# Performance work log

Measured on AMD Instinct MI355X. Metric: run time of the kernel, lower is better.

## Reference

```python
"""One inference step (DEPTH layers) of a hybrid chunk-causal streaming encoder.

Layer (Hymba-style parallel head groups inside a Conformer macaron block):
  x = x + 1/2 * SwiGLU_1(RMSNorm(x))
  h = RMSNorm(x); z = h @ w_in            (single combined input projection)
      z -> [conv value | conv gate | q | k | v]
      conv group : GLU -> causal depthwise conv (31) -> LayerNorm(channels) -> swish
      attn group : GQA 8q/2kv heads, QK RMS-norm, partial rotary (first 16 of 64 dims),
                   chunk-window mask (own chunk + 2 previous chunks), learned per-head sinks
  x = x + concat(conv_out, attn_out) @ w_out   (single output projection)
  x = x + 1/2 * SwiGLU_2(RMSNorm(x))

Inputs:
  x_prompt    (BATCH, SEQ, D_MODEL)          first frames of new streams, positions 0..SEQ-1
  x_sample    (DEC_BATCH, DEC_SEQ, D_MODEL)  next frames, positions PAST_LEN..PAST_LEN+DEC_SEQ-1
  state_conv  (DEPTH, DEC_BATCH, CONV_WIDTH-1, CONV_CH)     last 30 GLU rows per stream
  cache_k_win (DEPTH, DEC_BATCH, WINDOW, N_KV_HEADS, HEAD_DIM) last 128 keys (normed, rotated)
  cache_v_win (DEPTH, DEC_BATCH, WINDOW, N_KV_HEADS, HEAD_DIM) last 128 values
  weights with a leading DEPTH axis.
Outputs (tuple):
  y_prompt          (BATCH, SEQ, D_MODEL)
  y_sample          (DEC_BATCH, DEC_SEQ, D_MODEL)
  conv_state_prompt (DEPTH, BATCH, CONV_WIDTH-1, CONV_CH)
  k_win_prompt      (DEPTH, BATCH, WINDOW, N_KV_HEADS, HEAD_DIM)
  v_win_prompt      (DEPTH, BATCH, WINDOW, N_KV_HEADS, HEAD_DIM)
  conv_state_sample (DEPTH, DEC_BATCH, CONV_WIDTH-1, CONV_CH)
  k_win_sample      (DEPTH, DEC_BATCH, WINDOW, N_KV_HEADS, HEAD_DIM)
  v_win_sample      (DEPTH, DEC_BATCH, WINDOW, N_KV_HEADS, HEAD_DIM)
"""
import jax, jax.numpy as jnp
from jax import lax

D_MODEL = 1024
BATCH = 4
SEQ = 8192
DEPTH = 1
DEC_BATCH = 32
DEC_SEQ = 16
PAST_LEN = 4096

CHUNK = 64
CONV_CH = 512
CONV_WIDTH = 31
N_HEADS = 8
N_KV_HEADS = 2
HEAD_DIM = 64
Q_PER_KV = N_HEADS // N_KV_HEADS
ATTN_WIDTH = N_HEADS * HEAD_DIM
KV_WIDTH = N_KV_HEADS * HEAD_DIM
MIX_WIDTH = CONV_CH + ATTN_WIDTH
IN_COLS = 2 * CONV_CH + ATTN_WIDTH + 2 * KV_WIDTH
SPLITS = [CONV_CH, 2 * CONV_CH, 2 * CONV_CH + ATTN_WIDTH, 2 * CONV_CH + ATTN_WIDTH + KV_WIDTH]
WINDOW = 128
WINDOW_CHUNKS = WINDOW // CHUNK
ROPE_DIM = HEAD_DIM // 4
ROPE_THETA = 500000.0
D_FF = 2816
EPS = 1e-6


def rms_norm(x, g):
    xf = x.astype(jnp.float32)
    y = xf * lax.rsqrt(jnp.mean(xf * xf, axis=-1, keepdims=True) + EPS)
    return (y * g.astype(jnp.float32)).astype(x.dtype)


def layer_norm(x, g, b):
    xf = x.astype(jnp.float32)
    mu = jnp.mean(xf, axis=-1, keepdims=True)
    xc = xf - mu
    y = xc * lax.rsqrt(jnp.mean(xc * xc, axis=-1, keepdims=True) + EPS)
    return (y * g.astype(jnp.float32) + b.astype(jnp.float32)).astype(x.dtype)


def swiglu_ffn(x, g, w_up, w_down):
    a, b = jnp.split(rms_norm(x, g) @ w_up, 2, axis=-1)
    return (jax.nn.silu(a) * b) @ w_down


def partial_rope(x, pos):
    half = ROPE_DIM // 2
    inv = jnp.power(jnp.float32(ROPE_THETA), -jnp.arange(half, dtype=jnp.float32) / half)
    ang = pos.astype(jnp.float32)[:, None] * inv[None, :]
    cos = jnp.cos(ang)[:, None, :]
    sin = jnp.sin(ang)[:, None, :]
    xf = x.astype(jnp.float32)
    x1, x2 = xf[..., :half], xf[..., half:ROPE_DIM]
    out = jnp.concatenate([x1 * cos - x2 * sin, x2 * cos + x1 * sin, xf[..., ROPE_DIM:]], axis=-1)
    return out.astype(x.dtype)


def sink_attend(q, k, v, key_valid, sinks):
    s = jnp.einsum('bnqhgd,bnkhd->bnhgqk', q, k, preferred_element_type=jnp.float32) * (HEAD_DIM ** -0.5)
    if key_valid is not None:
        s = jnp.where(key_valid[None, :, None, None, None, :], s, -jnp.inf)
    sink = jnp.broadcast_to(sinks.astype(jnp.float32).reshape(1, 1, N_KV_HEADS, Q_PER_KV, 1, 1), s.shape[:-1] + (1,))
    p = jax.nn.softmax(jnp.concatenate([s, sink], axis=-1), axis=-1)[..., :-1]
    return jnp.einsum('bnhgqk,bnkhd->bnqhgd', p.astype(v.dtype), v)


def banded_window_attention(q, k, v, sinks):
    B, T = q.shape[:2]
    n_c = T // CHUNK
    qb = q.reshape(B, n_c, CHUNK, N_KV_HEADS, Q_PER_KV, HEAD_DIM)

    def band(t):
        tc = t.reshape(B, n_c, CHUNK, N_KV_HEADS, HEAD_DIM)
        tp = jnp.pad(tc, ((0, 0), (WINDOW_CHUNKS, 0), (0, 0), (0, 0), (0, 0)))
        return jnp.concatenate([tp[:, j:j + n_c] for j in range(WINDOW_CHUNKS + 1)], axis=2)

    kb, vb = band(k), band(v)
    key_chunk = jnp.arange(n_c)[:, None] - WINDOW_CHUNKS + jnp.arange(WINDOW_CHUNKS + 1)[None, :]
    valid = jnp.repeat(key_chunk >= 0, CHUNK, axis=1)
    o = sink_attend(qb, kb, vb, valid, sinks)
    return o.reshape(B, T, ATTN_WIDTH)


def conv_tail(u_hist, w_dw, b_dw, g_cn, b_cn):
    y = lax.conv_general_dilated(u_hist, w_dw[:, None, :], window_strides=(1,), padding='VALID',
                                 dimension_numbers=('NWC', 'WIO', 'NWC'), feature_group_count=CONV_CH)
    return jax.nn.silu(layer_norm(y + b_dw, g_cn, b_cn))


def encoder_layer(x, pos, conv_prev, k_prev, v_prev, g_ff1, w_ff1_in, w_ff1_out, g_mix, w_in, g_q, g_k,
                  sinks, w_dw, b_dw, g_cn, b_cn, w_out, g_ff2, w_ff2_in, w_ff2_out):
    B, T, _ = x.shape
    x = x + 0.5 * swiglu_ffn(x, g_ff1, w_ff1_in, w_ff1_out)
    z = rms_norm(x, g_mix) @ w_in
    cv, cg, q, k, v = jnp.split(z, SPLITS, axis=-1)
    u = cv * jax.nn.sigmoid(cg)
    if conv_prev is None:
        conv_prev = jnp.zeros((B, CONV_WIDTH - 1, CONV_CH), u.dtype)
    u_hist = jnp.concatenate([conv_prev, u], axis=1)
    c_out = conv_tail(u_hist, w_dw, b_dw, g_cn, b_cn)
    new_conv = u_hist[:, -(CONV_WIDTH - 1):]
    q = partial_rope(rms_norm(q.reshape(B, T, N_HEADS, HEAD_DIM), g_q), pos)
    k = partial_rope(rms_norm(k.reshape(B, T, N_KV_HEADS, HEAD_DIM), g_k), pos)
    v = v.reshape(B, T, N_KV_HEADS, HEAD_DIM)
    if k_prev is None:
        a_out = banded_window_attention(q, k, v, sinks)
        k_all, v_all = k, v
    else:
        k_all = jnp.concatenate([k_prev, k], axis=1)
        v_all = jnp.concatenate([v_prev, v], axis=1)
        qs = q.reshape(B, 1, T, N_KV_HEADS, Q_PER_KV, HEAD_DIM)
        a_out = sink_attend(qs, k_all[:, None], v_all[:, None], None, sinks).reshape(B, T, ATTN_WIDTH)
    x = x + jnp.concatenate([c_out, a_out], axis=-1) @ w_out
    x = x + 0.5 * swiglu_ffn(x, g_ff2, w_ff2_in, w_ff2_out)
    return x, new_conv, k_all[:, -WINDOW:], v_all[:, -WINDOW:]


def setup_inputs(seed: int = 0) -> dict:
    key = jax.random.key(seed)
    ks = jax.random.split(key, 24)
    f32 = jnp.float32
    nrm = lambda k, shape, s: jax.random.normal(k, shape, f32) * s
    L = DEPTH
    return {
        "x_prompt": nrm(ks[0], (BATCH, SEQ, D_MODEL), 1.0),
        "x_sample": nrm(ks[1], (DEC_BATCH, DEC_SEQ, D_MODEL), 1.0),
        "state_conv": nrm(ks[2], (L, DEC_BATCH, CONV_WIDTH - 1, CONV_CH), 0.5),
        "cache_k_win": nrm(ks[3], (L, DEC_BATCH, WINDOW, N_KV_HEADS, HEAD_DIM), 1.0),
        "cache_v_win": nrm(ks[4], (L, DEC_BATCH, WINDOW, N_KV_HEADS, HEAD_DIM), 1.0),
        "g_ff1": 1.0 + nrm(ks[5], (L, D_MODEL), 0.02),
        "w_ff1_in": nrm(ks[6], (L, D_MODEL, 2 * D_FF), D_MODEL ** -0.5),
        "w_ff1_out": nrm(ks[7], (L, D_FF, D_MODEL), D_FF ** -0.5),
        "g_mix": 1.0 + nrm(ks[8], (L, D_MODEL), 0.02),
        "w_in": nrm(ks[9], (L, D_MODEL, IN_COLS), D_MODEL ** -0.5),
        "g_q": 1.0 + nrm(ks[10], (L, HEAD_DIM), 0.02),
        "g_k": 1.0 + nrm(ks[11], (L, HEAD_DIM), 0.02),
        "sinks": nrm(ks[12], (L, N_HEADS), 0.5),
        "w_dw": nrm(ks[13], (L, CONV_WIDTH, CONV_CH), CONV_WIDTH ** -0.5),
        "b_dw": nrm(ks[14], (L, CONV_CH), 0.02),
        "g_cn": 1.0 + nrm(ks[15], (L, CONV_CH), 0.02),
        "b_cn": nrm(ks[16], (L, CONV_CH), 0.02),
        "w_out": nrm(ks[17], (L, MIX_WIDTH, D_MODEL), MIX_WIDTH ** -0.5),
        "g_ff2": 1.0 + nrm(ks[18], (L, D_MODEL), 0.02),
        "w_ff2_in": nrm(ks[19], (L, D_MODEL, 2 * D_FF), D_MODEL ** -0.5),
        "w_ff2_out": nrm(ks[20], (L, D_FF, D_MODEL), D_FF ** -0.5),
    }


def reference(x_prompt, x_sample, state_conv, cache_k_win, cache_v_win, g_ff1, w_ff1_in, w_ff1_out,
              g_mix, w_in, g_q, g_k, sinks, w_dw, b_dw, g_cn, b_cn, w_out, g_ff2, w_ff2_in, w_ff2_out):
    pos_p = jnp.arange(x_prompt.shape[1], dtype=jnp.int32)
    pos_s = PAST_LEN + jnp.arange(x_sample.shape[1], dtype=jnp.int32)
    hp, hs = x_prompt, x_sample
    cp_l, kp_l, vp_l, cs_l, kss_l, vs_l = [], [], [], [], [], []
    for l in range(DEPTH):
        w = (g_ff1[l], w_ff1_in[l], w_ff1_out[l], g_mix[l], w_in[l], g_q[l], g_k[l], sinks[l], w_dw[l],
             b_dw[l], g_cn[l], b_cn[l], w_out[l], g_ff2[l], w_ff2_in[l], w_ff2_out[l])
        hp, cp, kp, vp = encoder_layer(hp, pos_p, None, None, None, *w)
        hs, cs, kss, vs = encoder_layer(hs, pos_s, state_conv[l], cache_k_win[l], cache_v_win[l], *w)
        cp_l.append(cp); kp_l.append(kp); vp_l.append(vp)
        cs_l.append(cs); kss_l.append(kss); vs_l.append(vs)
    conv_state_prompt = jnp.stack(cp_l)
    k_win_prompt = jnp.stack(kp_l)
    v_win_prompt = jnp.stack(vp_l)
    conv_state_sample = jnp.stack(cs_l)
    k_win_sample = jnp.stack(kss_l)
    v_win_sample = jnp.stack(vs_l)
    return (hp, hs, conv_state_prompt, k_win_prompt, v_win_prompt, conv_state_sample, k_win_sample, v_win_sample)
```

## Files before the change

### kernel.hip

```cpp
#include <hip/hip_runtime.h>
#include <cstdio>
#include <cstdint>
#include <cmath>

#define LAS __attribute__((address_space(3)))
typedef unsigned short bf16_t;
typedef short bf16x8 __attribute__((ext_vector_type(8)));
typedef float f32x4 __attribute__((ext_vector_type(4)));
typedef float f32x2 __attribute__((ext_vector_type(2)));
typedef unsigned u32x4 __attribute__((ext_vector_type(4)));
typedef unsigned u32x2 __attribute__((ext_vector_type(2)));
typedef int i32x4 __attribute__((ext_vector_type(4)));

constexpr int D = 1024, TP = 8192, NBP = 4, NBS = 32, TS = 16, MP = NBP * TP, MS = NBS * TS, M = MP + MS;
constexpr int FF = 2816, NUP = 2 * FF, NIN = 1792, CC = 512, HD = 64, PAST = 4096;
constexpr int CW = 31, HIST = CW - 1, WIN = 128;
constexpr int KSROWS = 160;
constexpr int USROWS = HIST + TS;
constexpr float EPS = 1e-6f;
constexpr float LOG2E = 1.4426950408889634f;
constexpr float QSCALE = 0.125f * LOG2E;

constexpr size_t O_YP = 0, O_YS = (size_t)MP * D, O_CSP = O_YS + (size_t)MS * D, O_KWP = O_CSP + (size_t)NBP * HIST * CC,
                 O_VWP = O_KWP + (size_t)NBP * WIN * 128, O_CSS = O_VWP + (size_t)NBP * WIN * 128, O_KWS = O_CSS + (size_t)NBS * HIST * CC,
                 O_VWS = O_KWS + (size_t)NBS * WIN * 128, O_END = O_VWS + (size_t)NBS * WIN * 128;

constexpr size_t al(size_t x) { return (x + 4095) & ~(size_t)4095; }
constexpr size_t WS_CTL = 0;
constexpr size_t WS_W1T = 1u << 20;
constexpr size_t WS_W2T = WS_W1T + al((size_t)NUP * D * 2);
constexpr size_t WS_WINT = WS_W2T + al((size_t)D * FF * 2);
constexpr size_t WS_WOT = WS_WINT + al((size_t)NIN * D * 2);
constexpr size_t WS_W3T = WS_WOT + al((size_t)D * D * 2);
constexpr size_t WS_W4T = WS_W3T + al((size_t)NUP * D * 2);
constexpr size_t WS_ROPE = WS_W4T + al((size_t)D * FF * 2);
constexpr size_t WS_SSQ0 = WS_ROPE + al((size_t)TP * 8 * 8);
constexpr size_t WS_SSQ1 = WS_SSQ0 + al((size_t)M * 16 * 4);
constexpr size_t WS_SSQ2 = WS_SSQ1 + al((size_t)M * 16 * 4);
constexpr size_t WS_KS = WS_SSQ2 + al((size_t)M * 16 * 4);
constexpr size_t WS_VTS = WS_KS + al((size_t)NBS * KSROWS * 128 * 2);
constexpr size_t WS_US = WS_VTS + al((size_t)NBS * 128 * KSROWS * 2);
constexpr size_t WS_AB = WS_US + al((size_t)NBS * USROWS * CC * 2);
constexpr size_t WS_X1 = WS_AB + al((size_t)M * D * 2);
constexpr size_t WS_ACT = WS_X1 + al((size_t)M * D * 4);
constexpr size_t WS_A8 = WS_X1;
constexpr size_t WS_W3Q = WS_A8 + al((size_t)M * D);
constexpr size_t WS_W1Q = WS_W3Q + al((size_t)NUP * D);
constexpr size_t WS_RS = WS_W1Q + al((size_t)NUP * D);
constexpr size_t WS_CS3 = WS_RS + al((size_t)M * 4);
constexpr size_t WS_CS1 = WS_CS3 + al((size_t)NUP * 4);
static_assert(WS_CS1 + (size_t)NUP * 4 <= WS_ACT, "int8 operands fit in the f32 scratch");
constexpr size_t WS_END = WS_ACT + al((size_t)M * FF * 2);
constexpr size_t WS_UP = WS_ACT;
constexpr size_t WS_Q = WS_UP + al((size_t)MP * CC * 2);
constexpr size_t WS_KP = WS_Q + al((size_t)M * 512 * 2);
constexpr size_t WS_VTP = WS_KP + al((size_t)MP * 128 * 2);
constexpr size_t WS_MIX = WS_VTP + al((size_t)MP * 128 * 2);
static_assert(WS_MIX + (size_t)M * D * 2 <= WS_END, "overlay fits");

constexpr int LDS_BYTES = 155648;
constexpr int SSQ_LDS_OFF = 131072;

__device__ __forceinline__ unsigned cvt_pk_bf16(float lo, float hi) { unsigned r; asm volatile("v_cvt_pk_bf16_f32 %0, %1, %2" : "=v"(r) : "v"(lo), "v"(hi)); return r; }
__device__ __forceinline__ float bf2f(bf16_t h) { return __uint_as_float((unsigned)h << 16); }
__device__ __forceinline__ bf16_t f2bf(float f) { return (bf16_t)(cvt_pk_bf16(f, 0.f) & 0xffffu); }
__device__ __forceinline__ float silu_f(float a) { return a * __builtin_amdgcn_rcpf(1.0f + __builtin_amdgcn_exp2f(-a * LOG2E)); }
__device__ __forceinline__ float sigmoid_f(float a) { return __builtin_amdgcn_rcpf(1.0f + __builtin_amdgcn_exp2f(-a * LOG2E)); }
__device__ __forceinline__ float sum_rows4(float x) {
    float a = x, b = x;
    asm volatile("s_nop 1\n\tv_permlane16_swap_b32 %0, %1" : "+v"(a), "+v"(b));
    float t = a + b; a = t; b = t;
    asm volatile("s_nop 1\n\tv_permlane32_swap_b32 %0, %1" : "+v"(a), "+v"(b));
    return a + b;
}
__device__ __forceinline__ float max_rows4(float x) {
    float a = x, b = x;
    asm volatile("s_nop 1\n\tv_permlane16_swap_b32 %0, %1" : "+v"(a), "+v"(b));
    float t = fmaxf(a, b); a = t; b = t;
    asm volatile("s_nop 1\n\tv_permlane32_swap_b32 %0, %1" : "+v"(a), "+v"(b));
    return fmaxf(a, b);
}
__device__ __forceinline__ float wave_sum(float v) {
#pragma unroll
    for (int o = 1; o < 64; o <<= 1) v += __shfl_xor(v, o);
    return v;
}
__device__ __forceinline__ float dpp_row_sum(float v) {
    v += __builtin_bit_cast(float, __builtin_amdgcn_update_dpp(0, __builtin_bit_cast(int, v), 0xB1, 0xF, 0xF, true));
    v += __builtin_bit_cast(float, __builtin_amdgcn_update_dpp(0, __builtin_bit_cast(int, v), 0x4E, 0xF, 0xF, true));
    v += __builtin_bit_cast(float, __builtin_amdgcn_update_dpp(0, __builtin_bit_cast(int, v), 0x124, 0xF, 0xF, true));
    v += __builtin_bit_cast(float, __builtin_amdgcn_update_dpp(0, __builtin_bit_cast(int, v), 0x128, 0xF, 0xF, true));
    return v;
}
__device__ __forceinline__ void wave_sum2(float& a, float& b) {
    a = dpp_row_sum(a); b = dpp_row_sum(b);
    a = sum_rows4(a); b = sum_rows4(b);
}
__device__ __forceinline__ float row_rstd(const float* ssq, int r) {
    const f32x4* p = (const f32x4*)(ssq + (size_t)r * 16);
    const f32x4 a = p[0], b = p[1], c = p[2], d = p[3];
    const f32x4 s = (a + b) + (c + d);
    return rsqrtf(((s.x + s.y) + (s.z + s.w)) * (1.0f / D) + EPS);
}

namespace pg8 {
constexpr int BM = 256, BK = 64, HALF = 128, HTB = HALF * BK * 2, STAGE_BYTES = 8 * HTB, NXCD = 8, WGM = 8;
__host__ __device__ __forceinline__ int lds_byte(int r, int c) { const int st = (r >> 4) * 2 + (c >> 5), rr = r & 15, cc = c & 31, ob = rr * 64 + cc * 2; return st * 1024 + (ob ^ (((ob >> 9) & 1) << 5)); }
__host__ __device__ __forceinline__ void stage_rc(int b, int& R, int& C) { const int st = b / 1024, sb = b % 1024, swz = sb ^ (((sb >> 9) & 1) << 5); R = (st >> 1) * 16 + swz / 64; C = (st & 1) * 32 + (swz % 64) / 2; }
__host__ __device__ __forceinline__ int perm32(int rho) { const int n = rho >> 4, i = rho & 15; return 8 * (i >> 2) + 4 * n + (i & 3); }

struct Unit { int pm, pn; };
struct Gemm { const bf16_t* A; const bf16_t* Bt; int M, N, K; };

struct StaticOrder {
    int nM, nN, nwg, G, c;
    __host__ __device__ void init(int M_, int N_, int G_, int c_) { nM = M_ / BM; nN = N_ / BM; nwg = nM * nN; G = G_; c = c_; }
    __host__ __device__ bool next(int i, Unit& u) const {
        const long L = (long)i * G + c; if (L >= nwg) return false;
        int wgid = (int)L; { const int q = nwg / NXCD, r = nwg % NXCD, xcd = wgid % NXCD, off = wgid / NXCD; wgid = (xcd < r ? xcd * (q + 1) : r * (q + 1) + (xcd - r) * q) + off; }
        const int nig = WGM * nN, gid = wgid / nig, fm = gid * WGM, gsz = (nM - fm) < WGM ? (nM - fm) : WGM;
        u.pm = fm + ((wgid % nig) % gsz); u.pn = (wgid % nig) / gsz; return true;
    }
    __device__ __forceinline__ void a_ready(const Unit&) const {}
    __device__ __forceinline__ void done(const Unit&) const {}
};

__device__ __forceinline__ f32x4 mma16(bf16x8 b, bf16x8 a, f32x4 c) { return __builtin_amdgcn_mfma_f32_16x16x32_bf16(b, a, c, 0, 0, 0); }
__device__ __forceinline__ i32x4 mma16(bf16x8 b, bf16x8 a, i32x4 c) { return __builtin_amdgcn_mfma_i32_16x16x64_i8(__builtin_bit_cast(i32x4, b), __builtin_bit_cast(i32x4, a), c, 0, 0, 0); }
template <bool I8> struct AccT { typedef f32x4 type; };
template <> struct AccT<true> { typedef i32x4 type; };
template <class Epi, class Sched, bool ALIGN_EPI, bool SP2, bool I8 = false>
__device__ __forceinline__ void gemm_phase(LAS unsigned char* lds, const Gemm g, const Sched& S, const Epi& E) {
    int tid = threadIdx.x; asm volatile("" : "+v"(tid));
    const int wid = __builtin_amdgcn_readfirstlane(tid >> 6), lane = tid & 63, wr = wid >> 2, wc = wid & 3, fr = lane & 15, fq = lane >> 4;
    const int K = g.K, nt = K / BK;
    unsigned voffA[2], voffB[2];
#pragma unroll
    for (int i = 0; i < 2; ++i) { int R, C; stage_rc(tid * 16 + i * 8192, R, C); const int Rb = Epi::PERM ? ((R & ~31) + perm32(R & 31)) : R;
        voffA[i] = (unsigned)(R * K + C) * 2u; voffB[i] = (unsigned)(Rb * K + C) * 2u; }
    const size_t kstep = (size_t)(BK * 2);
    const size_t hstep = (size_t)HALF * K * 2;
    const size_t tstep = 2 * hstep;
    const unsigned ldsw = (unsigned)wid * 1024u;
    const int aoff = lds_byte(wr * 64 + fr, fq * 8), boff = lds_byte(wc * 32 + fr, fq * 8);
#define PG8_SA(b, h) (((b) * 2 + (h)) * HTB)
#define PG8_SB(b, h) ((4 + (b) * 2 + (h)) * HTB)
#define PG8_STAGE(bufoff, gbase, voff) do { _Pragma("unroll") for (int _i = 0; _i < 2; ++_i) \
        __builtin_amdgcn_global_load_lds((const unsigned*)((const char*)(gbase) + (voff)[_i]), (LAS unsigned*)(lds + (bufoff) + ldsw + _i * 8192), 16, 0, 0); } while (0)
#define PG8_LDA(dst, b, h) do { _Pragma("unroll") for (int m = 0; m < 4; ++m) _Pragma("unroll") for (int k = 0; k < 2; ++k) dst[m][k] = *(const LAS bf16x8*)(lds + PG8_SA(b, h) + aoff + m * 2048 + k * 1024); } while (0)
#define PG8_LDB(dst, b, h) do { _Pragma("unroll") for (int n = 0; n < 2; ++n) _Pragma("unroll") for (int k = 0; k < 2; ++k) dst[n][k] = *(const LAS bf16x8*)(lds + PG8_SB(b, h) + boff + n * 2048 + k * 1024); } while (0)
#define PG8_MMA(ai, bj, At, Bt) do { __builtin_amdgcn_s_setprio(1); _Pragma("unroll") for (int m = 0; m < 4; ++m) _Pragma("unroll") for (int n = 0; n < 2; ++n) _Pragma("unroll") for (int k = 0; k < 2; ++k) \
        acc[ai][bj][m][n] = mma16(Bt[n][k], At[m][k], acc[ai][bj][m][n]); __builtin_amdgcn_s_setprio(0); } while (0)
#define PG8_WAIT_V(n) asm volatile("s_waitcnt vmcnt(" #n ")" ::: "memory")
#define PG8_WAIT_L(n) asm volatile("s_waitcnt lgkmcnt(" #n ")" ::: "memory")
#define PG8_BAR __builtin_amdgcn_s_barrier()
#define PG8_SCHED __builtin_amdgcn_sched_barrier(0)
    Unit cur, nxt; int ui = 0;
    if (!S.next(0, cur)) return;
    typedef typename AccT<I8>::type acc_t;
    acc_t acc[2][2][4][2];
#pragma unroll
    for (int a = 0; a < 2; ++a)
#pragma unroll
        for (int b = 0; b < 2; ++b)
#pragma unroll
            for (int m = 0; m < 4; ++m)
#pragma unroll
                for (int n = 0; n < 2; ++n) acc[a][b][m][n] = acc_t{};
    bf16x8 At[4][2], B0[2][2], B1[2][2];
    const char* cA = (const char*)g.A + (size_t)cur.pm * tstep; const char* cB = (const char*)g.Bt + (size_t)cur.pn * tstep;
    S.a_ready(cur);
    if constexpr (SP2) {
        PG8_STAGE(PG8_SB(0, 0), cB, voffB); PG8_STAGE(PG8_SB(0, 1), cB + hstep, voffB); PG8_STAGE(PG8_SA(0, 0), cA, voffA); PG8_STAGE(PG8_SA(0, 1), cA + hstep, voffA);
        if (wr == 1) PG8_BAR;
        PG8_WAIT_V(2); PG8_BAR;
        PG8_STAGE(PG8_SB(1, 0), cB + kstep, voffB); PG8_STAGE(PG8_SA(1, 0), cA + kstep, voffA); PG8_STAGE(PG8_SB(1, 1), cB + hstep + kstep, voffB);
        PG8_WAIT_V(6); PG8_BAR;
    } else {
        PG8_STAGE(PG8_SB(0, 0), cB, voffB); PG8_STAGE(PG8_SA(0, 0), cA, voffA); PG8_STAGE(PG8_SB(0, 1), cB + hstep, voffB); PG8_STAGE(PG8_SA(0, 1), cA + hstep, voffA);
        if (wr == 1) PG8_BAR;
        PG8_WAIT_V(4); PG8_BAR;
        PG8_STAGE(PG8_SB(1, 0), cB + kstep, voffB); PG8_STAGE(PG8_SA(1, 0), cA + kstep, voffA); PG8_STAGE(PG8_SB(1, 1), cB + hstep + kstep, voffB);
        PG8_WAIT_V(6); PG8_BAR;
    }
    for (;;) {
        const bool has_next = S.next(ui + 1, nxt);
        const char* nA = has_next ? (const char*)g.A + (size_t)nxt.pm * tstep : cA; const char* nB = has_next ? (const char*)g.Bt + (size_t)nxt.pn * tstep : cB;
        for (int t = 0; t < nt; t += 2) {
            const bool last = (t == nt - 2);
            const char* a1 = cA + (size_t)(t + 1) * kstep;
            const char* a2 = last ? nA : cA + (size_t)(t + 2) * kstep; const char* b2 = last ? nB : cB + (size_t)(t + 2) * kstep;
            const char* a3 = a2 + kstep; const char* b3 = b2 + kstep;
            if (last && has_next) S.a_ready(nxt);
            if (last) E.prefetch(cur, wid, lane, lds);
            if constexpr (SP2) {
            PG8_LDB(B0, 0, 0); PG8_LDB(B1, 0, 1); PG8_SCHED; PG8_LDA(At, 0, 0); PG8_STAGE(PG8_SA(1, 1), a1 + hstep, voffA);
            PG8_WAIT_V(8); PG8_WAIT_L(0); PG8_BAR; PG8_MMA(0, 0, At, B0); PG8_MMA(0, 1, At, B1); PG8_BAR; PG8_SCHED;
            PG8_LDA(At, 0, 1); PG8_STAGE(PG8_SB(0, 0), b2, voffB); PG8_STAGE(PG8_SB(0, 1), b2 + hstep, voffB); PG8_STAGE(PG8_SA(0, 0), a2, voffA);
            PG8_WAIT_V(8); PG8_WAIT_L(0); PG8_BAR; PG8_MMA(1, 0, At, B0); PG8_MMA(1, 1, At, B1); PG8_BAR; PG8_SCHED;
            PG8_LDB(B0, 1, 0); PG8_LDB(B1, 1, 1); PG8_SCHED; PG8_LDA(At, 1, 0); PG8_STAGE(PG8_SA(0, 1), a2 + hstep, voffA);
            PG8_WAIT_V(8); PG8_WAIT_L(0); PG8_BAR; PG8_MMA(0, 0, At, B0); PG8_MMA(0, 1, At, B1); PG8_BAR; PG8_SCHED;
            PG8_LDA(At, 1, 1); PG8_STAGE(PG8_SB(1, 0), b3, voffB); PG8_STAGE(PG8_SB(1, 1), b3 + hstep, voffB); PG8_STAGE(PG8_SA(1, 0), a3, voffA);
            PG8_WAIT_V(8); PG8_WAIT_L(0); PG8_BAR; PG8_MMA(1, 0, At, B0); PG8_MMA(1, 1, At, B1); PG8_BAR; PG8_SCHED;
            } else {
            PG8_LDB(B0, 0, 0); PG8_SCHED; PG8_LDA(At, 0, 0); PG8_STAGE(PG8_SA(1, 1), a1 + hstep, voffA);
            PG8_WAIT_L(8); PG8_BAR; PG8_WAIT_L(0); PG8_MMA(0, 0, At, B0); PG8_BAR; PG8_SCHED;
            PG8_LDB(B1, 0, 1); PG8_STAGE(PG8_SB(0, 0), b2, voffB);
            PG8_BAR; PG8_WAIT_L(0); PG8_MMA(0, 1, At, B1); PG8_BAR;
            PG8_LDA(At, 0, 1); PG8_STAGE(PG8_SA(0, 0), a2, voffA);
            PG8_BAR; PG8_WAIT_L(0); PG8_MMA(1, 0, At, B0); PG8_BAR; PG8_SCHED;
            PG8_STAGE(PG8_SB(0, 1), b2 + hstep, voffB);
            PG8_WAIT_V(6); PG8_BAR; PG8_MMA(1, 1, At, B1); PG8_BAR;
            PG8_LDB(B0, 1, 0); PG8_SCHED; PG8_LDA(At, 1, 0); PG8_STAGE(PG8_SA(0, 1), a2 + hstep, voffA);
            PG8_WAIT_L(8); PG8_BAR; PG8_WAIT_L(0); PG8_MMA(0, 0, At, B0); PG8_BAR; PG8_SCHED;
            PG8_LDB(B1, 1, 1); PG8_STAGE(PG8_SB(1, 0), b3, voffB);
            PG8_BAR; PG8_WAIT_L(0); PG8_MMA(0, 1, At, B1); PG8_BAR;
            PG8_LDA(At, 1, 1); PG8_STAGE(PG8_SA(1, 0), a3, voffA);
            PG8_BAR; PG8_WAIT_L(0); PG8_MMA(1, 0, At, B0); PG8_BAR; PG8_SCHED;
            PG8_STAGE(PG8_SB(1, 1), b3 + hstep, voffB);
            PG8_WAIT_V(6); PG8_BAR; PG8_MMA(1, 1, At, B1); PG8_BAR;
            }
        }
        if constexpr (ALIGN_EPI) { if (wr == 0) PG8_BAR; }
        E(acc, cur, wr, wc, fr, fq); S.done(cur);
        if (!has_next) break;
#pragma unroll
        for (int a = 0; a < 2; ++a)
#pragma unroll
            for (int b = 0; b < 2; ++b)
#pragma unroll
                for (int m = 0; m < 4; ++m)
#pragma unroll
                    for (int n = 0; n < 2; ++n) acc[a][b][m][n] = acc_t{};
        cur = nxt; cA = nA; cB = nB; ++ui;
        if constexpr (ALIGN_EPI) { if (wr == 1) PG8_BAR; }
    }
    PG8_WAIT_V(0);
    if constexpr (!ALIGN_EPI) { if (wr == 0) PG8_BAR; }
    PG8_BAR;
#undef PG8_SA
#undef PG8_SB
#undef PG8_STAGE
#undef PG8_LDA
#undef PG8_LDB
#undef PG8_MMA
#undef PG8_WAIT_V
#undef PG8_WAIT_L
#undef PG8_BAR
#undef PG8_SCHED
}
}

typedef const f32x4 (&AccRef)[2][2][4][2];
#define EPI_BIG_CALL() \
    __device__ __forceinline__ void operator()(AccRef acc, const pg8::Unit& u, int wr, int wc, int fr, int fq) const { \
        asm volatile("" : "+v"(fr), "+v"(fq));     \
        const int row0 = u.pm * 256 + wr * 64 + fr; \
        _Pragma("unroll") for (int gq = 0; gq < 8 / PF; ++gq) { \
            Pre p[PF]; \
            asm volatile("" ::: "memory"); \
            _Pragma("unroll") for (int i = 0; i < PF; ++i) { const int rg = gq * PF + i; p[i] = pre_big(row0 + (rg >> 2) * 128 + (rg & 3) * 16, u.pn, wc, fq); }     \
            asm volatile("" ::: "memory"); \
            _Pragma("unroll") for (int i = 0; i < PF; ++i) { const int rg = gq * PF + i; \
                rows(acc[rg >> 2][0][rg & 3][0], acc[rg >> 2][0][rg & 3][1], acc[rg >> 2][1][rg & 3][0], acc[rg >> 2][1][rg & 3][1], row0 + (rg >> 2) * 128 + (rg & 3) * 16, u.pn, wc, fq, p[i]); } } \
    }
__device__ __forceinline__ f32x4 ssq_quarter(const float* ssq, int r, int fq) { return *(const f32x4*)(ssq + (size_t)r * 16 + 4 * fq); }
__device__ __forceinline__ float rstd_from(const f32x4& q) {
    float s = (q.x + q.y) + (q.z + q.w);
    s = sum_rows4(s);
    return rsqrtf(s * (1.0f / D) + EPS);
}

__device__ __forceinline__ void ssq_prefetch(const float* ssq, int pm, int wid, int lane, LAS unsigned char* lds) {
#pragma unroll
    for (int i = 0; i < 2; ++i)
        __builtin_amdgcn_global_load_lds((const unsigned*)(ssq + ((size_t)pm * 256 + wid * 32 + i * 16) * 16 + lane * 4), (LAS unsigned*)(lds + SSQ_LDS_OFF + (wid * 32 + i * 16) * 64), 16, 0, 0);
}
struct EpiSwiglu {
    static constexpr bool PERM = true; static constexpr int PF = 8;
    bf16_t* O; const float* ssq; LAS unsigned char* lds;
    struct Pre { f32x4 q; };
    __device__ __forceinline__ Pre pre(int r, int pn, int wc, int fq) const { Pre p; p.q = ssq_quarter(ssq, r, fq); return p; }
    __device__ __forceinline__ Pre pre_big(int r, int pn, int wc, int fq) const { Pre p; p.q = *(const LAS f32x4*)(lds + SSQ_LDS_OFF + (r & 255) * 64 + fq * 16); return p; }
    __device__ __forceinline__ void prefetch(const pg8::Unit& u, int wid, int lane, LAS unsigned char* l) const { ssq_prefetch(ssq, u.pm, wid, lane, l); }
    __device__ __forceinline__ void rows(const f32x4& c00, const f32x4& c01, const f32x4& c10, const f32x4& c11, int r, int pn, int wc, int fq, const Pre& p) const {
        const float rs = rstd_from(p.q);
        float o[8];
#pragma unroll
        for (int j = 0; j < 4; ++j) { o[j] = silu_f(c00[j] * rs) * (c10[j] * rs); o[4 + j] = silu_f(c01[j] * rs) * (c11[j] * rs); }
        u32x4 w; w.x = cvt_pk_bf16(o[0], o[1]); w.y = cvt_pk_bf16(o[2], o[3]); w.z = cvt_pk_bf16(o[4], o[5]); w.w = cvt_pk_bf16(o[6], o[7]);
        { bf16_t* dst_ = O + (size_t)r * FF + pn * 128 + wc * 32 + 8 * fq;
          asm volatile("global_store_dwordx4 %0, %1, off sc1\n\ts_nop 1" :: "v"(dst_), "v"(w) : "memory"); }
    }
    EPI_BIG_CALL()
};

struct EpiSwigluI8 {
    static constexpr bool PERM = true;
    bf16_t* O; const float* rs; const float* cs; LAS unsigned char* lds;
    struct Pre { float sa; };
    __device__ __forceinline__ Pre pre(int r, int pn, int wc, int fq) const { Pre p; p.sa = rs[r]; return p; }
    __device__ __forceinline__ void prefetch(const pg8::Unit& u, int wid, int lane, LAS unsigned char* l) const {
        if (wid == 0) __builtin_amdgcn_global_load_lds((const unsigned*)(rs + (size_t)u.pm * 256 + lane * 4), (LAS unsigned*)(l + SSQ_LDS_OFF), 16, 0, 0);
        if (wid == 1) __builtin_amdgcn_global_load_lds((const unsigned*)(cs + (size_t)u.pn * 256 + lane * 4), (LAS unsigned*)(l + SSQ_LDS_OFF + 1024), 16, 0, 0);
    }
    __device__ __forceinline__ void emit(const f32x4& c00, const f32x4& c01, const f32x4& c10, const f32x4& c11, float sa, const f32x4& w00, const f32x4& w01, const f32x4& w10, const f32x4& w11,
                                         int r, int pn, int wc, int fq) const {
        float o[8];
#pragma unroll
        for (int j = 0; j < 4; ++j) { o[j] = silu_f(c00[j] * (sa * w00[j])) * (c10[j] * (sa * w10[j])); o[4 + j] = silu_f(c01[j] * (sa * w01[j])) * (c11[j] * (sa * w11[j])); }
        u32x4 w; w.x = cvt_pk_bf16(o[0], o[1]); w.y = cvt_pk_bf16(o[2], o[3]); w.z = cvt_pk_bf16(o[4], o[5]); w.w = cvt_pk_bf16(o[6], o[7]);
        { bf16_t* dst_ = O + (size_t)r * FF + pn * 128 + wc * 32 + 8 * fq;
          asm volatile("global_store_dwordx4 %0, %1, off sc1\n\ts_nop 1" :: "v"(dst_), "v"(w) : "memory"); }
    }
    __device__ __forceinline__ void rows(const f32x4& c00, const f32x4& c01, const f32x4& c10, const f32x4& c11, int r, int pn, int wc, int fq, const Pre& p) const {
        const float* cp = cs + (size_t)pn * 256 + wc * 32 + 8 * fq;
        emit(c00, c01, c10, c11, p.sa, *(const f32x4*)cp, *(const f32x4*)(cp + 4), *(const f32x4*)(cp + 128), *(const f32x4*)(cp + 132), r, pn, wc, fq);
    }
    template <class AccTy> __device__ __forceinline__ void operator()(const AccTy (&acc)[2][2][4][2], const pg8::Unit& u, int wr, int wc, int fr, int fq) const {
        { int l_ = threadIdx.x; asm volatile("" : "+v"(l_)); fr = l_ & 15; fq = (l_ >> 4) & 3; }
        const int row0 = u.pm * 256 + wr * 64 + fr;
        LAS const float* lr = (LAS const float*)(lds + SSQ_LDS_OFF); LAS const float* lc = lr + 256 + wc * 32 + 8 * fq;
        const f32x4 w00 = *(LAS const f32x4*)lc, w01 = *(LAS const f32x4*)(lc + 4), w10 = *(LAS const f32x4*)(lc + 128), w11 = *(LAS const f32x4*)(lc + 132);
#pragma unroll
        for (int rg = 0; rg < 8; ++rg) {
            const int ai = rg >> 2, m = rg & 3, r = row0 + ai * 128 + m * 16;
            const float sa = lr[r & 255];
            emit(__builtin_convertvector(acc[ai][0][m][0], f32x4), __builtin_convertvector(acc[ai][0][m][1], f32x4), __builtin_convertvector(acc[ai][1][m][0], f32x4), __builtin_convertvector(acc[ai][1][m][1], f32x4),
                 sa, w00, w01, w10, w11, r, u.pn, wc, fq);
        }
    }
};

template <int MODE> struct EpiResid {
    static constexpr bool PERM = true; static constexpr int PF = (MODE == 0) ? 2 : 4;
    const float* resP; const float* resS;
    float* out; bf16_t* xb; float* ssq; float scale;
    struct Pre { f32x4 r00, r01, r10, r11; u32x4 a, b; };
    __device__ __forceinline__ Pre pre(int r, int pn, int wc, int fq) const {
        Pre p; const size_t off = (size_t)r * D + pn * 256 + wc * 32 + 8 * fq;
        if (MODE == 0) { const float* rbase = (r >= MP) ? resS - (size_t)MP * D : resP;
            p.r00 = *(const f32x4*)(rbase + off); p.r01 = *(const f32x4*)(rbase + off + 4); p.r10 = *(const f32x4*)(rbase + off + 128); p.r11 = *(const f32x4*)(rbase + off + 132); }
        else { p.a = *(const u32x4*)(xb + off); p.b = *(const u32x4*)(xb + off + 128); }
        return p;
    }
    __device__ __forceinline__ Pre pre_big(int r, int pn, int wc, int fq) const { return pre(r, pn, wc, fq); }
    __device__ __forceinline__ void prefetch(const pg8::Unit&, int, int, LAS unsigned char*) const {}
    __device__ __forceinline__ void rows(const f32x4& c00, const f32x4& c01, const f32x4& c10, const f32x4& c11, int r, int pn, int wc, int fq, const Pre& p) const {
        const size_t off = (size_t)r * D + pn * 256 + wc * 32 + 8 * fq;
        f32x4 r00, r01, r10, r11;
        if (MODE == 0) { r00 = p.r00; r01 = p.r01; r10 = p.r10; r11 = p.r11; }
        else {
            const u32x4 a = p.a, b = p.b;
            r00 = (f32x4){__uint_as_float(a.x << 16), __uint_as_float(a.x & 0xffff0000u), __uint_as_float(a.y << 16), __uint_as_float(a.y & 0xffff0000u)};
            r01 = (f32x4){__uint_as_float(a.z << 16), __uint_as_float(a.z & 0xffff0000u), __uint_as_float(a.w << 16), __uint_as_float(a.w & 0xffff0000u)};
            r10 = (f32x4){__uint_as_float(b.x << 16), __uint_as_float(b.x & 0xffff0000u), __uint_as_float(b.y << 16), __uint_as_float(b.y & 0xffff0000u)};
            r11 = (f32x4){__uint_as_float(b.z << 16), __uint_as_float(b.z & 0xffff0000u), __uint_as_float(b.w << 16), __uint_as_float(b.w & 0xffff0000u)};
        }
        const f32x4 y00 = r00 + c00 * scale, y01 = r01 + c01 * scale, y10 = r10 + c10 * scale, y11 = r11 + c11 * scale;
        if (MODE == 2) {
            __builtin_nontemporal_store(y00, (f32x4*)(out + off)); __builtin_nontemporal_store(y01, (f32x4*)(out + off + 4)); __builtin_nontemporal_store(y10, (f32x4*)(out + off + 128)); __builtin_nontemporal_store(y11, (f32x4*)(out + off + 132));
        } else {
            u32x4 w0, w1;
            w0.x = cvt_pk_bf16(y00[0], y00[1]); w0.y = cvt_pk_bf16(y00[2], y00[3]); w0.z = cvt_pk_bf16(y01[0], y01[1]); w0.w = cvt_pk_bf16(y01[2], y01[3]);
            w1.x = cvt_pk_bf16(y10[0], y10[1]); w1.y = cvt_pk_bf16(y10[2], y10[3]); w1.z = cvt_pk_bf16(y11[0], y11[1]); w1.w = cvt_pk_bf16(y11[2], y11[3]);
            *(u32x4*)(xb + off) = w0; *(u32x4*)(xb + off + 128) = w1;
            float ss = (y00[0] * y00[0] + y00[1] * y00[1]) + (y00[2] * y00[2] + y00[3] * y00[3]) + (y01[0] * y01[0] + y01[1] * y01[1]) + (y01[2] * y01[2] + y01[3] * y01[3])
                     + (y10[0] * y10[0] + y10[1] * y10[1]) + (y10[2] * y10[2] + y10[3] * y10[3]) + (y11[0] * y11[0] + y11[1] * y11[1]) + (y11[2] * y11[2] + y11[3] * y11[3]);
            ss = sum_rows4(ss);
            if (fq == 0) ssq[(size_t)r * 16 + pn * 4 + wc] = ss;
        }
    }
    EPI_BIG_CALL()
};

struct EpiInProj {
    static constexpr bool PERM = true; static constexpr int PF = 1;
    unsigned char* ws; const float* gq; const float* gk; float* out; LAS unsigned char* lds;
    struct Pre { f32x4 q; };
    __device__ __forceinline__ Pre pre(int r, int pn, int wc, int fq) const { Pre p; p.q = ssq_quarter((const float*)(ws + WS_SSQ1), r, fq); return p; }
    __device__ __forceinline__ Pre pre_big(int r, int pn, int wc, int fq) const { Pre p; p.q = *(const LAS f32x4*)(lds + SSQ_LDS_OFF + (r & 255) * 64 + fq * 16); return p; }
    __device__ __forceinline__ void prefetch(const pg8::Unit& u, int wid, int lane, LAS unsigned char* l) const { ssq_prefetch((const float*)(ws + WS_SSQ1), u.pm, wid, lane, l); }
    __device__ __forceinline__ void rows(const f32x4& c00, const f32x4& c01, const f32x4& c10, const f32x4& c11, int r, int pn, int wc, int fq, const Pre& p) const {
        const bool sample = r >= MP;
        int b, t, pos;
        if (sample) { const int rr = r - MP; b = rr >> 4; t = rr & 15; pos = PAST + t; } else { b = r >> 13; t = r & (TP - 1); pos = t; }
        const float rs = rstd_from(p.q);
        if (pn < 4) {
            const int ch0 = pn * 128 + wc * 32 + 8 * fq;
            float o[8];
#pragma unroll
            for (int j = 0; j < 4; ++j) { o[j] = (c00[j] * rs) * sigmoid_f(c10[j] * rs); o[4 + j] = (c01[j] * rs) * sigmoid_f(c11[j] * rs); }
            u32x4 w; w.x = cvt_pk_bf16(o[0], o[1]); w.y = cvt_pk_bf16(o[2], o[3]); w.z = cvt_pk_bf16(o[4], o[5]); w.w = cvt_pk_bf16(o[6], o[7]);
            bf16_t* ud = sample ? (bf16_t*)(ws + WS_US) + ((size_t)(b * USROWS + HIST + t)) * CC + ch0 : (bf16_t*)(ws + WS_UP) + (size_t)r * CC + ch0;
            *(u32x4*)ud = w;
            float* dst = nullptr;
            if (sample) dst = out + O_CSS + ((size_t)(b * HIST + (HIST - TS) + t)) * CC + ch0;
            else if (t >= TP - HIST) dst = out + O_CSP + ((size_t)(b * HIST + (t - (TP - HIST)))) * CC + ch0;
            if (dst) { *(f32x4*)dst = (f32x4){o[0], o[1], o[2], o[3]}; *(f32x4*)(dst + 4) = (f32x4){o[4], o[5], o[6], o[7]}; }
        } else if (pn < 6 || wc < 2) {
            const bool isq = pn < 6;
            const int h = isq ? (pn - 4) * 4 + wc : wc;
            const float* gg = isq ? gq : gk;
            const f32x4 g00 = *(const f32x4*)(gg + 8 * fq), g01 = *(const f32x4*)(gg + 8 * fq + 4), g10 = *(const f32x4*)(gg + 32 + 8 * fq), g11 = *(const f32x4*)(gg + 32 + 8 * fq + 4);
            const float osc = isq ? QSCALE : 1.0f;
            f32x4 v00 = c00 * rs, v01 = c01 * rs, v10 = c10 * rs, v11 = c11 * rs;
            float ss = (v00[0] * v00[0] + v00[1] * v00[1]) + (v00[2] * v00[2] + v00[3] * v00[3]) + (v01[0] * v01[0] + v01[1] * v01[1]) + (v01[2] * v01[2] + v01[3] * v01[3])
                     + (v10[0] * v10[0] + v10[1] * v10[1]) + (v10[2] * v10[2] + v10[3] * v10[3]) + (v11[0] * v11[0] + v11[1] * v11[1]) + (v11[2] * v11[2] + v11[3] * v11[3]);
            ss = sum_rows4(ss);
            const float hn = rsqrtf(ss * (1.0f / HD) + EPS);
            v00 = v00 * hn * g00; v01 = v01 * hn * g01; v10 = v10 * hn * g10; v11 = v11 * hn * g11;
            f32x4 p0, p1;
#pragma unroll
            for (int j = 0; j < 4; ++j) { p0[j] = __shfl_xor(v00[j], 16); p1[j] = __shfl_xor(v01[j], 16); }
            if (fq < 2) {
                const f32x2* rp = (const f32x2*)(ws + WS_ROPE) + (size_t)pos * 8;
                const float sg = (fq == 0) ? -1.0f : 1.0f;
#pragma unroll
                for (int j = 0; j < 4; ++j) {
                    const f32x2 cs0 = rp[j], cs1 = rp[4 + j];
                    v00[j] = v00[j] * cs0.x + sg * p0[j] * cs0.y;
                    v01[j] = v01[j] * cs1.x + sg * p1[j] * cs1.y;
                }
            }
            u32x4 w0, w1;
            w0.x = cvt_pk_bf16(v00[0] * osc, v00[1] * osc); w0.y = cvt_pk_bf16(v00[2] * osc, v00[3] * osc); w0.z = cvt_pk_bf16(v01[0] * osc, v01[1] * osc); w0.w = cvt_pk_bf16(v01[2] * osc, v01[3] * osc);
            w1.x = cvt_pk_bf16(v10[0] * osc, v10[1] * osc); w1.y = cvt_pk_bf16(v10[2] * osc, v10[3] * osc); w1.z = cvt_pk_bf16(v11[0] * osc, v11[1] * osc); w1.w = cvt_pk_bf16(v11[2] * osc, v11[3] * osc);
            if (isq) {
                bf16_t* dst = (bf16_t*)(ws + WS_Q) + (size_t)r * 512 + h * 64 + 8 * fq;
                *(u32x4*)dst = w0; *(u32x4*)(dst + 32) = w1;
            } else {
                bf16_t* dst = sample ? (bf16_t*)(ws + WS_KS) + ((size_t)(b * KSROWS + WIN + t)) * 128 + h * 64 + 8 * fq : (bf16_t*)(ws + WS_KP) + (size_t)r * 128 + h * 64 + 8 * fq;
                *(u32x4*)dst = w0; *(u32x4*)(dst + 32) = w1;
                float* od = nullptr;
                if (sample) od = out + O_KWS + ((size_t)((b * WIN + (WIN - TS) + t) * 2 + h)) * 64 + 8 * fq;
                else if (t >= TP - WIN) od = out + O_KWP + ((size_t)((b * WIN + (t - (TP - WIN))) * 2 + h)) * 64 + 8 * fq;
                if (od) { *(f32x4*)od = v00; *(f32x4*)(od + 4) = v01; *(f32x4*)(od + 32) = v10; *(f32x4*)(od + 36) = v11; }
            }
        } else {
            const int kh = wc - 2;
            const f32x4 v00 = c00 * rs, v01 = c01 * rs, v10 = c10 * rs, v11 = c11 * rs;
            bf16_t* vt; size_t vs;
            if (sample) { vt = (bf16_t*)(ws + WS_VTS) + ((size_t)((b * 2 + kh) * 64)) * KSROWS + WIN + t; vs = KSROWS; }
            else { vt = (bf16_t*)(ws + WS_VTP) + ((size_t)((b * 2 + kh) * (TP / 64) + (t >> 6))) * 4096 + (t & 63); vs = 64; }
#pragma unroll
            for (int j = 0; j < 4; ++j) {
                vt[(size_t)(8 * fq + j) * vs] = f2bf(v00[j]); vt[(size_t)(8 * fq + 4 + j) * vs] = f2bf(v01[j]);
                vt[(size_t)(32 + 8 * fq + j) * vs] = f2bf(v10[j]); vt[(size_t)(32 + 8 * fq + 4 + j) * vs] = f2bf(v11[j]);
            }
            float* od = nullptr;
            if (sample) od = out + O_VWS + ((size_t)((b * WIN + (WIN - TS) + t) * 2 + kh)) * 64 + 8 * fq;
            else if (t >= TP - WIN) od = out + O_VWP + ((size_t)((b * WIN + (t - (TP - WIN))) * 2 + kh)) * 64 + 8 * fq;
            if (od) { *(f32x4*)od = v00; *(f32x4*)(od + 4) = v01; *(f32x4*)(od + 32) = v10; *(f32x4*)(od + 36) = v11; }
        }
    }
    EPI_BIG_CALL()
};

template <int KS, int MT, bool I8, class Epi>
__device__ __forceinline__ void small_gemm(const bf16_t* A, const bf16_t* Bt, int N, int K, const Epi& E, LAS unsigned char* lds, int bid, int G, int wave, int lane, int wpc_in = 0) {
    constexpr int MTN = MS / (16 * MT);
    const int NT = MTN * (N / 256) * 4, NI = NT * KS, wpc = wpc_in ? wpc_in : (NI + G - 1) / G, nb = K / 64;
    asm volatile("" : "+v"(lane));
    const int fr = lane & 15, g = lane >> 4;
    for (int i0 = 0; i0 < wpc; i0 += 8) {
        const int i = i0 + wave, item = bid * wpc + i;
        const bool active = (i < wpc) && (item < NI);
        const int t = active ? item / KS : 0, ksl = item % KS;
        const int mt = t % MTN, nq = t / MTN, pn = nq >> 2, wc = nq & 3;
        const int r = MP + mt * (16 * MT) + fr;
        typedef typename pg8::AccT<I8>::type acc_t;
        acc_t acc[MT][2][2];
#pragma unroll
        for (int mi = 0; mi < MT; ++mi)
#pragma unroll
            for (int bj = 0; bj < 2; ++bj)
#pragma unroll
                for (int n = 0; n < 2; ++n) acc[mi][bj][n] = acc_t{};
        if (active) {
            const int b0 = (nb * ksl) / KS, b1 = (nb * (ksl + 1)) / KS;
            const bf16_t* ap = A + (size_t)r * K + g * 8;
            const bf16_t* bp = Bt + (size_t)(pn * 256 + wc * 32 + 8 * (fr >> 2) + (fr & 3)) * K + g * 8;
            bf16x8 afA[2][MT], bfA[2][2][2], afB[2][MT], bfB[2][2][2];
#define SG_LOAD(af, bf, kb) do { const int k0_ = (kb) * 64; _Pragma("unroll") for (int s_ = 0; s_ < 2; ++s_) { \
            _Pragma("unroll") for (int mi = 0; mi < MT; ++mi) af[s_][mi] = *(const bf16x8*)(ap + (size_t)(16 * mi) * K + k0_ + s_ * 32); \
            _Pragma("unroll") for (int bj = 0; bj < 2; ++bj) _Pragma("unroll") for (int n = 0; n < 2; ++n) bf[s_][bj][n] = *(const bf16x8*)(bp + (size_t)(4 * n + 128 * bj) * K + k0_ + s_ * 32); } } while (0)
#define SG_MMA(af, bf) do { _Pragma("unroll") for (int s_ = 0; s_ < 2; ++s_) _Pragma("unroll") for (int bj = 0; bj < 2; ++bj) _Pragma("unroll") for (int n = 0; n < 2; ++n) { \
            _Pragma("unroll") for (int mi = 0; mi < MT; ++mi) acc[mi][bj][n] = pg8::mma16(bf[s_][bj][n], af[s_][mi], acc[mi][bj][n]); } } while (0)
            SG_LOAD(afA, bfA, b0);
            for (int kb = b0; kb < b1; kb += 2) {
                const int kb1 = (kb + 1 < b1) ? kb + 1 : b1 - 1, kb2 = (kb + 2 < b1) ? kb + 2 : b1 - 1;
                __builtin_amdgcn_sched_barrier(0);
                SG_LOAD(afB, bfB, kb1);
                __builtin_amdgcn_sched_barrier(0);
                SG_MMA(afA, bfA);
                __builtin_amdgcn_sched_barrier(0);
                SG_LOAD(afA, bfA, kb2);
                __builtin_amdgcn_sched_barrier(0);
                if (kb + 1 < b1) SG_MMA(afB, bfB);
            }
#undef SG_LOAD
#undef SG_MMA
        }
        if constexpr (KS > 1) {
            static_assert(KS == 1 || KS == 8, "KS: 1 or 8 (all eight waves of the workgroup on one tile)");
            LAS acc_t* red = (LAS acc_t*)lds;
            if (ksl != 0) {
#pragma unroll
                for (int mi = 0; mi < MT; ++mi)
#pragma unroll
                    for (int bj = 0; bj < 2; ++bj)
#pragma unroll
                        for (int n = 0; n < 2; ++n) red[(ksl - 1) * (MT * 256) + ((mi * 2 + bj) * 2 + n) * 64 + lane] = acc[mi][bj][n];
            }
            __syncthreads();
            if (ksl == 0) {
#pragma unroll
                for (int q = 0; q < KS - 1; ++q)
#pragma unroll
                    for (int mi = 0; mi < MT; ++mi)
#pragma unroll
                        for (int bj = 0; bj < 2; ++bj)
#pragma unroll
                            for (int n = 0; n < 2; ++n) acc[mi][bj][n] += red[q * (MT * 256) + ((mi * 2 + bj) * 2 + n) * 64 + lane];
            }
            __syncthreads();
        }
        if (active && ksl == 0) {
#pragma unroll
            for (int mi = 0; mi < MT; ++mi) { const typename Epi::Pre p = E.pre(r + 16 * mi, pn, wc, g);
                E.rows(__builtin_convertvector(acc[mi][0][0], f32x4), __builtin_convertvector(acc[mi][0][1], f32x4), __builtin_convertvector(acc[mi][1][0], f32x4), __builtin_convertvector(acc[mi][1][1], f32x4), r + 16 * mi, pn, wc, g, p); }
        }
    }
}

struct TItem { const float* W; const float* g; bf16_t* WT; int Nsrc, srccol0, K, destrow0, k0; };
__device__ __forceinline__ void p0_tload(const TItem& t, float (&v)[32], int lane) {
#pragma unroll
    for (int i = 0; i < 32; ++i) { const int kk = 2 * i + (lane >> 5); v[i] = t.W[(size_t)(t.k0 + kk) * t.Nsrc + t.srccol0 + (lane & 31)]; }
}
__device__ __forceinline__ void p0_tfinish(const TItem& t, const float (&v)[32], LAS float* scr, int lane) {
#pragma unroll
    for (int i = 0; i < 32; ++i) { const int kk = 2 * i + (lane >> 5); scr[kk * 33 + (lane & 31)] = v[i]; }
    asm volatile("s_waitcnt lgkmcnt(0)" ::: "memory");
    const int c = lane & 7;
    f32x4 g0 = (f32x4){1.f, 1.f, 1.f, 1.f}, g1 = g0;
    if (t.g) { g0 = *(const f32x4*)(t.g + t.k0 + 8 * c); g1 = *(const f32x4*)(t.g + t.k0 + 8 * c + 4); }
#pragma unroll
    for (int j = 0; j < 4; ++j) { const int n = (lane >> 3) + 8 * j; const LAS float* sp = scr + (8 * c) * 33 + n;
        u32x4 o; o.x = cvt_pk_bf16(sp[0 * 33] * g0.x, sp[1 * 33] * g0.y); o.y = cvt_pk_bf16(sp[2 * 33] * g0.z, sp[3 * 33] * g0.w); o.z = cvt_pk_bf16(sp[4 * 33] * g1.x, sp[5 * 33] * g1.y); o.w = cvt_pk_bf16(sp[6 * 33] * g1.z, sp[7 * 33] * g1.w);
        *(u32x4*)(t.WT + (size_t)(t.destrow0 + n) * t.K + t.k0 + 8 * c) = o; }
    asm volatile("s_waitcnt lgkmcnt(0)" ::: "memory");
}
__device__ __forceinline__ int src_up(int nb) { const int pn = nb >> 3, p0 = (nb & 7) * 32, bj = p0 >> 7; return bj * FF + pn * 128 + (p0 & 127); }
__device__ __forceinline__ int src_in(int nb) {
    const int pn = nb >> 3, p0 = (nb & 7) * 32, bj = p0 >> 7, wc = (p0 & 127) >> 5;
    if (pn < 4) return bj * CC + pn * 128 + wc * 32;
    if (pn < 6) return 1024 + ((pn - 4) * 4 + wc) * 64 + bj * 32;
    return (wc < 2) ? 1536 + wc * 64 + bj * 32 : 1664 + (wc - 2) * 64 + bj * 32;
}

struct Args { const float* in[21]; float* out; unsigned char* ws; float inv[8]; };

constexpr int I_UP = (D / 64) * (NUP / 32), I_DN = (FF / 64) * (D / 32), I_IN = (D / 64) * (NIN / 32), I_O = (D / 64) * (D / 32);
constexpr int NITEMS = 2 * I_UP + 2 * I_DN + I_IN + I_O;
constexpr int NITEMS_EARLY = I_UP + I_DN + I_IN + I_O;
__device__ __forceinline__ TItem p0_decode(const Args& a, int it) {
    unsigned char* ws = a.ws; int r = it < NITEMS ? it : NITEMS - 1; TItem t;
    if (r < I_UP) { const int nblk = NUP / 32, kb = r / nblk, nb = r % nblk; t = TItem{a.in[6], a.in[5], (bf16_t*)(ws + WS_W1T), NUP, src_up(nb), D, nb * 32, kb * 64}; return t; } r -= I_UP;
    if (r < I_DN) { const int nblk = D / 32, kb = r / nblk, nb = r % nblk; t = TItem{a.in[7], nullptr, (bf16_t*)(ws + WS_W2T), D, nb * 32, FF, nb * 32, kb * 64}; return t; } r -= I_DN;
    if (r < I_IN) { const int nblk = NIN / 32, kb = r / nblk, nb = r % nblk; t = TItem{a.in[9], a.in[8], (bf16_t*)(ws + WS_WINT), NIN, src_in(nb), D, nb * 32, kb * 64}; return t; } r -= I_IN;
    if (r < I_O) { const int nblk = D / 32, kb = r / nblk, nb = r % nblk; t = TItem{a.in[17], nullptr, (bf16_t*)(ws + WS_WOT), D, nb * 32, D, nb * 32, kb * 64}; return t; } r -= I_O;
    if (r < I_UP) { const int nblk = NUP / 32, kb = r / nblk, nb = r % nblk; t = TItem{a.in[19], a.in[18], (bf16_t*)(ws + WS_W3T), NUP, src_up(nb), D, nb * 32, kb * 64}; return t; } r -= I_UP;
    { const int nblk = D / 32, kb = r / nblk, nb = r % nblk; t = TItem{a.in[20], nullptr, (bf16_t*)(ws + WS_W4T), D, nb * 32, FF, nb * 32, kb * 64}; return t; }
}
__device__ __forceinline__ void weights_convert(const Args& a, LAS unsigned char* lds, int it0, int it1, int gw, int NGW, int wave, int lane) {
    LAS float* scr = (LAS float*)(lds + wave * 16896);
    for (int it = it0 + gw; it < it1; it += 2 * NGW) {
        const TItem t0 = p0_decode(a, it), t1 = p0_decode(a, it + NGW < it1 ? it + NGW : it);
        float v0[32], v1[32];
        p0_tload(t0, v0, lane); p0_tload(t1, v1, lane);
        p0_tfinish(t0, v0, scr, lane);
        if (it + NGW < it1) p0_tfinish(t1, v1, scr + 64 * 33, lane);
    }
}


__device__ __forceinline__ void w8_strip(const float* W, const float* g, signed char* Wq, float* cs, int nb, LAS unsigned char* lds, int wave, int lane) {
    LAS float* scr = (LAS float*)(lds + wave * 16896);
    LAS float* red = (LAS float*)(lds + 139264);
    const int src0 = src_up(nb), k0 = 128 * wave, c = lane & 7;
    TItem t0{W, nullptr, nullptr, NUP, src0, D, 0, k0}, t1{W, nullptr, nullptr, NUP, src0, D, 0, k0 + 64};
    float v0[32], v1[32];
    p0_tload(t0, v0, lane); p0_tload(t1, v1, lane);
#pragma unroll
    for (int i = 0; i < 32; ++i) { const int kk = 2 * i + (lane >> 5); scr[kk * 33 + (lane & 31)] = v0[i]; scr[64 * 33 + kk * 33 + (lane & 31)] = v1[i]; }
    asm volatile("s_waitcnt lgkmcnt(0)" ::: "memory");
    float val[2][4][8]; float mx[4];
#pragma unroll
    for (int h = 0; h < 2; ++h) { const f32x4 ga = *(const f32x4*)(g + k0 + 64 * h + 8 * c), gb = *(const f32x4*)(g + k0 + 64 * h + 8 * c + 4);
#pragma unroll
        for (int j = 0; j < 4; ++j) { const LAS float* sp = scr + h * (64 * 33) + (8 * c) * 33 + (lane >> 3) + 8 * j;
#pragma unroll
            for (int i = 0; i < 8; ++i) val[h][j][i] = sp[i * 33] * (i < 4 ? ga[i] : gb[i - 4]); } }
#pragma unroll
    for (int j = 0; j < 4; ++j) { float m = 0.f;
#pragma unroll
        for (int h = 0; h < 2; ++h)
#pragma unroll
            for (int i = 0; i < 8; ++i) m = fmaxf(m, fabsf(val[h][j][i]));
        m = fmaxf(m, __shfl_xor(m, 1)); m = fmaxf(m, __shfl_xor(m, 2)); m = fmaxf(m, __shfl_xor(m, 4));
        mx[j] = m; }
    if (c == 0) {
#pragma unroll
        for (int j = 0; j < 4; ++j) red[wave * 32 + (lane >> 3) + 8 * j] = mx[j]; }
    __syncthreads();
#pragma unroll
    for (int j = 0; j < 4; ++j) { float m = 0.f;
#pragma unroll
        for (int w = 0; w < 8; ++w) m = fmaxf(m, red[w * 32 + (lane >> 3) + 8 * j]);
        mx[j] = m; }
#pragma unroll
    for (int j = 0; j < 4; ++j) { const int n = (lane >> 3) + 8 * j; const float inv = mx[j] > 0.f ? 127.0f / mx[j] : 0.f;
        if (wave == 0 && c == 0) cs[nb * 32 + n] = mx[j] > 0.f ? mx[j] * (1.0f / 127.0f) : 1.0f;
#pragma unroll
        for (int h = 0; h < 2; ++h) { unsigned lo = 0u, hi = 0u;
#pragma unroll
            for (int i = 0; i < 4; ++i) { lo |= ((unsigned)(int)rintf(val[h][j][i] * inv) & 0xffu) << (8 * i); hi |= ((unsigned)(int)rintf(val[h][j][4 + i] * inv) & 0xffu) << (8 * i); }
            *(u32x2*)(Wq + (size_t)(nb * 32 + n) * D + k0 + 64 * h + 8 * c) = (u32x2){lo, hi}; } }
    __syncthreads();
}
template <int NR> __device__ __forceinline__ void q8_rows(unsigned char* ws, const float* ssq, int m0, int lane) {
    const bf16_t* AB = (const bf16_t*)(ws + WS_AB); signed char* A8 = (signed char*)(ws + WS_A8); float* RS = (float*)(ws + WS_RS);
    u32x4 xa[NR], xb[NR]; float sq[NR];
#pragma unroll
    for (int q = 0; q < NR; ++q) { const bf16_t* row = AB + (size_t)(m0 + q) * D; xa[q] = *(const u32x4*)(row + 8 * lane); xb[q] = *(const u32x4*)(row + 512 + 8 * lane); sq[q] = lane < 16 ? ssq[(size_t)(m0 + q) * 16 + lane] : 0.f; }
#pragma unroll
    for (int q = 0; q < NR; ++q) {
        float s = dpp_row_sum(sq[q]); s = __builtin_bit_cast(float, __builtin_amdgcn_readfirstlane(__builtin_bit_cast(int, s)));
        const float rstd = rsqrtf(s * (1.0f / D) + EPS);
        float v[16];
#pragma unroll
        for (int i = 0; i < 4; ++i) { const unsigned a = xa[q][i], b = xb[q][i];
            v[2 * i] = __uint_as_float(a << 16) * rstd; v[2 * i + 1] = __uint_as_float(a & 0xffff0000u) * rstd; v[8 + 2 * i] = __uint_as_float(b << 16) * rstd; v[8 + 2 * i + 1] = __uint_as_float(b & 0xffff0000u) * rstd; }
        float m = 0.f;
#pragma unroll
        for (int i = 0; i < 16; ++i) m = fmaxf(m, fabsf(v[i]));
        m = fmaxf(m, __shfl_xor(m, 1)); m = fmaxf(m, __shfl_xor(m, 2)); m = fmaxf(m, __shfl_xor(m, 4)); m = fmaxf(m, __shfl_xor(m, 8)); m = max_rows4(m);
        const float inv = m > 0.f ? 127.0f / m : 0.f;
        unsigned p[4];
#pragma unroll
        for (int i = 0; i < 4; ++i) { unsigned w = 0u;
#pragma unroll
            for (int e = 0; e < 4; ++e) w |= ((unsigned)(int)rintf(v[4 * i + e] * inv) & 0xffu) << (8 * e);
            p[i] = w; }
        signed char* orow = A8 + (size_t)(m0 + q) * D;
        *(u32x2*)(orow + 8 * lane) = (u32x2){p[0], p[1]}; *(u32x2*)(orow + 512 + 8 * lane) = (u32x2){p[2], p[3]};
        if (lane == 0) RS[m0 + q] = m > 0.f ? m * (1.0f / 127.0f) : 1.0f;
    }
}
template <int NR> __device__ __forceinline__ void x_rows(const Args& a, int m0, int lane) {
    bf16_t* AB = (bf16_t*)(a.ws + WS_AB); float* ssq0 = (float*)(a.ws + WS_SSQ0);
    f32x4 v[NR][4];
#pragma unroll
    for (int q = 0; q < NR; ++q) { const int m = m0 + q;
        const float* xrow = (m < MP) ? a.in[0] + (size_t)m * D : a.in[1] + (size_t)(m - MP) * D;
        const f32x4* xr = (const f32x4*)xrow + lane;
#pragma unroll
        for (int j = 0; j < 4; ++j) v[q][j] = xr[64 * j]; }
    float t[NR + 1];
#pragma unroll
    for (int q = 0; q < NR; ++q) { float s = 0.f;
#pragma unroll
        for (int j = 0; j < 4; ++j) s += (v[q][j].x * v[q][j].x + v[q][j].y * v[q][j].y) + (v[q][j].z * v[q][j].z + v[q][j].w * v[q][j].w);
        t[q] = s; }
    t[NR] = 0.f;
#pragma unroll
    for (int q = 0; q < NR; q += 2) wave_sum2(t[q], t[q + 1]);
#pragma unroll
    for (int q = 0; q < NR; ++q) { const int m = m0 + q;
        u32x2* o8 = (u32x2*)(AB + (size_t)m * D) + lane;
#pragma unroll
        for (int j = 0; j < 4; ++j) { u32x2 w; w.x = cvt_pk_bf16(v[q][j].x, v[q][j].y); w.y = cvt_pk_bf16(v[q][j].z, v[q][j].w); o8[64 * j] = w; }
        if (lane < 16) ssq0[(size_t)m * 16 + lane] = (lane == 0) ? t[q] : 0.f; }
}

template <int NR> __device__ __forceinline__ void xq8_rows(const Args& a, int m0, int lane) {
    signed char* A8 = (signed char*)(a.ws + WS_A8); float* RS = (float*)(a.ws + WS_RS);
    f32x4 v[NR][4];
#pragma unroll
    for (int q = 0; q < NR; ++q) { const int m = m0 + q;
        const float* xrow = (m < MP) ? a.in[0] + (size_t)m * D : a.in[1] + (size_t)(m - MP) * D;
        const f32x4* xr = (const f32x4*)xrow + lane;
#pragma unroll
        for (int j = 0; j < 4; ++j) v[q][j] = xr[64 * j]; }
    float t[NR + 1], mxv[NR + 1];
#pragma unroll
    for (int q = 0; q < NR; ++q) { float s = 0.f, m = 0.f;
#pragma unroll
        for (int j = 0; j < 4; ++j) { s += (v[q][j].x * v[q][j].x + v[q][j].y * v[q][j].y) + (v[q][j].z * v[q][j].z + v[q][j].w * v[q][j].w);
            m = fmaxf(fmaxf(m, fmaxf(fabsf(v[q][j].x), fabsf(v[q][j].y))), fmaxf(fabsf(v[q][j].z), fabsf(v[q][j].w))); }
        t[q] = s; mxv[q] = m; }
    t[NR] = 0.f;
#pragma unroll
    for (int q = 0; q < NR; q += 2) wave_sum2(t[q], t[q + 1]);
#pragma unroll
    for (int q = 0; q < NR; ++q) { const int m = m0 + q;
        float mx = mxv[q]; mx = fmaxf(mx, __shfl_xor(mx, 1)); mx = fmaxf(mx, __shfl_xor(mx, 2)); mx = fmaxf(mx, __shfl_xor(mx, 4)); mx = fmaxf(mx, __shfl_xor(mx, 8)); mx = max_rows4(mx);
        const float rstd = rsqrtf(t[q] * (1.0f / D) + EPS), inv = mx > 0.f ? 127.0f / mx : 0.f;
        unsigned* o4 = (unsigned*)(A8 + (size_t)m * D) + lane;
#pragma unroll
        for (int j = 0; j < 4; ++j) { const f32x4 x4 = v[q][j];
            o4[64 * j] = ((unsigned)(int)rintf(x4.x * inv) & 0xffu) | (((unsigned)(int)rintf(x4.y * inv) & 0xffu) << 8) | (((unsigned)(int)rintf(x4.z * inv) & 0xffu) << 16) | (((unsigned)(int)rintf(x4.w * inv) & 0xffu) << 24); }
        if (lane == 0) RS[m] = mx > 0.f ? mx * rstd * (1.0f / 127.0f) : 1.0f; }
}

__device__ __forceinline__ void p0_prologue(const Args& a, LAS unsigned char* lds) {
    int tid = threadIdx.x; asm volatile("" : "+v"(tid));
    const int lane = tid & 63, wave = tid >> 6;
    const int gw = blockIdx.x * 8 + wave, NGW = gridDim.x * 8;
    unsigned char* ws = a.ws;
    for (int nb = blockIdx.x; nb < NUP / 32; nb += gridDim.x) w8_strip(a.in[6], a.in[5], (signed char*)(ws + WS_W1Q), (float*)(ws + WS_CS1), nb, lds, wave, lane);
    { const int nsw = (NUP / 32) * 8, gwr = gw >= nsw ? gw - nsw : gw + NGW - nsw;
      weights_convert(a, lds, I_UP, NITEMS_EARLY, NGW > nsw ? gwr : gw, NGW, wave, lane); }
    for (int m0 = gw * 8; m0 < MP; m0 += NGW * 8) xq8_rows<8>(a, m0, lane);
    for (int m = MP + gw; m < M; m += NGW) xq8_rows<1>(a, m, lane);
    const int gt = blockIdx.x * 512 + tid, NGT = gridDim.x * 512;
    f32x2* rope = (f32x2*)(ws + WS_ROPE);
    for (int i = gt; i < TP * 8; i += NGT) {
        const int pos = i >> 3, k = i & 7;
        const float ang = (float)pos * a.inv[k];
        const double rev = (double)ang * 0.15915494309189535;
        const float fr = (float)(rev - rint(rev));
        rope[i] = (f32x2){__builtin_amdgcn_cosf(fr), __builtin_amdgcn_sinf(fr)};
    }
    bf16_t* KS = (bf16_t*)(ws + WS_KS); bf16_t* VTS = (bf16_t*)(ws + WS_VTS); bf16_t* US = (bf16_t*)(ws + WS_US);
    for (int i = gt; i < NBS * WIN * 128; i += NGT) {
        const int c = i & 127, row = (i >> 7) & (WIN - 1), b = i >> 14;
        const float kv = a.in[3][i], vv = a.in[4][i];
        KS[((size_t)(b * KSROWS + row)) * 128 + c] = f2bf(kv);
        VTS[((size_t)(b * 128 + c)) * KSROWS + row] = f2bf(vv);
        if (row >= TS) { a.out[O_KWS + ((size_t)(b * WIN + row - TS)) * 128 + c] = kv; a.out[O_VWS + ((size_t)(b * WIN + row - TS)) * 128 + c] = vv; }
    }
    for (int i = gt; i < NBS * 128 * 16; i += NGT) { const int k = i & 15, rowd = i >> 4; VTS[(size_t)rowd * KSROWS + WIN + TS + k] = 0; }
    for (int i = gt; i < NBS * HIST * CC; i += NGT) {
        const int c = i & (CC - 1), row = (i >> 9) % HIST, b = (i >> 9) / HIST;
        const float uv = a.in[2][i];
        US[((size_t)(b * USROWS + row)) * CC + c] = f2bf(uv);
        if (row >= TS) a.out[O_CSS + ((size_t)(b * HIST + row - TS)) * CC + c] = uv;
    }
}

constexpr int ATT_VT_OFF = 192 * 128, ATT_VT_STRIDE = 400, ATT_BUF = ATT_VT_OFF + 64 * ATT_VT_STRIDE;
constexpr int ATT_UNITS_P = NBP * (TP / 64) * 2, ATT_UNITS = ATT_UNITS_P + NBS * 2;
constexpr int CONV_UNITS = MP / 16 + NBS;

struct AttUnit { const bf16_t* kb; const bf16_t* vt; int nkt; bool sample; };
__device__ __forceinline__ AttUnit att_decode(unsigned char* ws, int unit) {
    AttUnit u;
    if (unit < ATT_UNITS_P) { const int kh = unit & 1, c = (unit >> 1) & 127, b = unit >> 8, cs = c >= 2 ? c - 2 : 0;
        u.nkt = (c - cs + 1) * 4; u.sample = false;
        u.kb = (const bf16_t*)(ws + WS_KP) + ((size_t)(b * TP + cs * 64)) * 128 + kh * 64;
        u.vt = (const bf16_t*)(ws + WS_VTP) + ((size_t)((b * 2 + kh) * (TP / 64) + cs)) * 4096; }
    else { const int p = unit - ATT_UNITS_P, b = p >> 1, kh = p & 1;
        u.nkt = 9; u.sample = true;
        u.kb = (const bf16_t*)(ws + WS_KS) + ((size_t)(b * KSROWS)) * 128 + kh * 64;
        u.vt = (const bf16_t*)(ws + WS_VTS) + ((size_t)((b * 2 + kh) * 64)) * KSROWS; }
    return u;
}
__device__ __forceinline__ void att_stage_load(const AttUnit& u, int tid, u32x4 (&kp)[3], u32x4 (&vp)[3]) {
    const int nk = u.nkt * 16;
#pragma unroll
    for (int i = 0; i < 3; ++i) {
        const int p = tid + 512 * i; int row = p >> 3; const int ch = p & 7; row = row < nk ? row : nk - 1;
        kp[i] = *(const u32x4*)(u.kb + (size_t)row * 128 + ch * 8);
        if (u.sample) { int pp = p < 1280 ? p : 1279; const int d = pp / 20, q = pp - d * 20; vp[i] = *(const u32x4*)(u.vt + (size_t)d * KSROWS + q * 8); }
        else { const int jmax = (u.nkt >> 2) - 1, j = i < jmax ? i : jmax; vp[i] = *(const u32x4*)(u.vt + (size_t)j * 4096 + (p & 511) * 8); }
    }
}
__device__ __forceinline__ void att_stage_write(const AttUnit& u, int tid, LAS unsigned char* buf, const u32x4 (&kp)[3], const u32x4 (&vp)[3]) {
    const int nk = u.nkt * 16;
#pragma unroll
    for (int i = 0; i < 3; ++i) {
        const int p = tid + 512 * i; int row = p >> 3; const int ch = p & 7; row = row < nk ? row : nk - 1;
        *(LAS u32x4*)(buf + row * 128 + ((ch ^ ((row >> 1) & 7)) << 4)) = kp[i];
        if (u.sample) { int pp = p < 1280 ? p : 1279; const int d = pp / 20, q = pp - d * 20; *(LAS u32x4*)(buf + ATT_VT_OFF + d * ATT_VT_STRIDE + q * 16) = vp[i]; }
        else { const int jmax = (u.nkt >> 2) - 1, j = i < jmax ? i : jmax; const int d = (p & 511) >> 3, q = p & 7; *(LAS u32x4*)(buf + ATT_VT_OFF + d * ATT_VT_STRIDE + j * 128 + q * 16) = vp[i]; }
    }
}
__device__ __forceinline__ void attn_compute(const bf16x8 (&qf)[2][2], LAS const unsigned char* buf, int nkt, float sink0, float sink1, bf16_t* o0, bf16_t* o1, int lane) {
    const int fr = lane & 15, g = lane >> 4;
    f32x4 S[2][12];
    const float NEG = -INFINITY;
#pragma unroll
    for (int kt = 0; kt < 12; ++kt) {
        const int ktc = kt < nkt ? kt : nkt - 1, row = ktc * 16 + fr, sw = (row >> 1) & 7;
        const bf16x8 k0 = *(LAS const bf16x8*)(buf + row * 128 + ((g ^ sw) << 4)), k1 = *(LAS const bf16x8*)(buf + row * 128 + (((g + 4) ^ sw) << 4));
        const bool ok = kt < nkt;
#pragma unroll
        for (int qt = 0; qt < 2; ++qt) {
            f32x4 c = (f32x4){0.f, 0.f, 0.f, 0.f};
            c = __builtin_amdgcn_mfma_f32_16x16x32_bf16(k0, qf[qt][0], c, 0, 0, 0);
            c = __builtin_amdgcn_mfma_f32_16x16x32_bf16(k1, qf[qt][1], c, 0, 0, 0);
            S[qt][kt] = ok ? c : (f32x4){NEG, NEG, NEG, NEG};
        }
    }
    bf16x8 pf[2][6]; float linv[2];
#pragma unroll
    for (int qt = 0; qt < 2; ++qt) {
        const float sink = qt ? sink1 : sink0;
        float mx = sink;
#pragma unroll
        for (int kt = 0; kt < 12; ++kt) mx = fmaxf(mx, fmaxf(fmaxf(S[qt][kt][0], S[qt][kt][1]), fmaxf(S[qt][kt][2], S[qt][kt][3])));
        mx = max_rows4(mx);
        float l = 0.f;
#pragma unroll
        for (int kt = 0; kt < 12; ++kt) {
#pragma unroll
            for (int j = 0; j < 4; ++j) { const float p = __builtin_amdgcn_exp2f(S[qt][kt][j] - mx); S[qt][kt][j] = p; l += p; }
        }
        l = sum_rows4(l);
        l += __builtin_amdgcn_exp2f(sink - mx);
        linv[qt] = 1.0f / l;
#pragma unroll
        for (int kk = 0; kk < 6; ++kk) {
            u32x4 w; w.x = cvt_pk_bf16(S[qt][2 * kk][0], S[qt][2 * kk][1]); w.y = cvt_pk_bf16(S[qt][2 * kk][2], S[qt][2 * kk][3]);
            w.z = cvt_pk_bf16(S[qt][2 * kk + 1][0], S[qt][2 * kk + 1][1]); w.w = cvt_pk_bf16(S[qt][2 * kk + 1][2], S[qt][2 * kk + 1][3]);
            pf[qt][kk] = __builtin_bit_cast(bf16x8, w);
        }
    }
    f32x4 O[2][4];
    const int kkmax = (nkt - 1) >> 1;
    LAS const unsigned char* vb = buf + ATT_VT_OFF + fr * ATT_VT_STRIDE + g * 8;
#pragma unroll
    for (int dt = 0; dt < 4; ++dt) {
        O[0][dt] = (f32x4){0.f, 0.f, 0.f, 0.f}; O[1][dt] = (f32x4){0.f, 0.f, 0.f, 0.f};
#pragma unroll
        for (int kk = 0; kk < 6; ++kk) {
            const int kkc = kk < kkmax ? kk : kkmax;
            const u32x2 a0 = *(LAS const u32x2*)(vb + dt * 16 * ATT_VT_STRIDE + kkc * 64), a1 = *(LAS const u32x2*)(vb + dt * 16 * ATT_VT_STRIDE + kkc * 64 + 32);
            u32x4 aw; aw.x = a0.x; aw.y = a0.y; aw.z = a1.x; aw.w = a1.y;
            const bf16x8 af = __builtin_bit_cast(bf16x8, aw);
            O[0][dt] = __builtin_amdgcn_mfma_f32_16x16x32_bf16(af, pf[0][kk], O[0][dt], 0, 0, 0);
            O[1][dt] = __builtin_amdgcn_mfma_f32_16x16x32_bf16(af, pf[1][kk], O[1][dt], 0, 0, 0);
        }
    }
#pragma unroll
    for (int qt = 0; qt < 2; ++qt) {
        bf16_t* ob = (qt ? o1 : o0) + (size_t)fr * D + 4 * g;
#pragma unroll
        for (int dt = 0; dt < 4; ++dt) {
            const f32x4 v = O[qt][dt] * linv[qt];
            u32x2 w; w.x = cvt_pk_bf16(v[0], v[1]); w.y = cvt_pk_bf16(v[2], v[3]);
            *(u32x2*)(ob + dt * 16) = w;
        }
    }
}

__device__ __forceinline__ void attn_phase(const Args& a, LAS unsigned char* lds, int tid, int first, int G) {
    asm volatile("" : "+v"(tid));
    unsigned char* ws = a.ws;
    const int lane = tid & 63, wave = __builtin_amdgcn_readfirstlane(tid >> 6), fr = lane & 15, g = lane >> 4;
    const bf16_t* Q = (const bf16_t*)(ws + WS_Q); bf16_t* MIX = (bf16_t*)(ws + WS_MIX);
    const float* sinks = a.in[12];
    if (first >= ATT_UNITS) return;
    AttUnit cur = att_decode(ws, first);
    u32x4 kp[3], vp[3];
    att_stage_load(cur, tid, kp, vp);
    int par = 0;
    for (int unit = first; unit < ATT_UNITS; unit += G, par ^= 1) {
        LAS unsigned char* buf = lds + par * ATT_BUF;
        att_stage_write(cur, tid, buf, kp, vp);
        const bf16_t* q0; const bf16_t* q1; bf16_t* o0; bf16_t* o1; float sk0, sk1; bool work;
        if (!cur.sample) { const int kh = unit & 1, c = (unit >> 1) & 127, b = unit >> 8, h = kh * 4 + (wave >> 1), tok0 = c * 64 + (wave & 1) * 32;
            q0 = Q + ((size_t)(b * TP + tok0)) * 512 + h * 64; q1 = q0 + 16 * 512;
            o0 = MIX + ((size_t)(b * TP + tok0)) * D + 512 + h * 64; o1 = o0 + 16 * D; sk0 = sk1 = sinks[h] * LOG2E; work = true; }
        else { const int p = unit - ATT_UNITS_P, b = p >> 1, kh = p & 1, h0 = kh * 4 + (wave & 1) * 2;
            q0 = Q + ((size_t)(MP + b * TS)) * 512 + h0 * 64; q1 = q0 + 64;
            o0 = MIX + ((size_t)(MP + b * TS)) * D + 512 + h0 * 64; o1 = o0 + 64; sk0 = sinks[h0] * LOG2E; sk1 = sinks[h0 + 1] * LOG2E; work = wave < 2; }
        bf16x8 qf[2][2];
        qf[0][0] = *(const bf16x8*)(q0 + fr * 512 + g * 8); qf[0][1] = *(const bf16x8*)(q0 + fr * 512 + 32 + g * 8);
        qf[1][0] = *(const bf16x8*)(q1 + fr * 512 + g * 8); qf[1][1] = *(const bf16x8*)(q1 + fr * 512 + 32 + g * 8);
        const int nkt = cur.nkt;
        __syncthreads();
        const int nu = unit + G < ATT_UNITS ? unit + G : unit;
        cur = att_decode(ws, nu);
        att_stage_load(cur, tid, kp, vp);
        if (work) attn_compute(qf, buf, nkt, sk0, sk1, o0, o1, lane);
    }
    __syncthreads();
}

struct ConvUnit { const bf16_t* ub; int jmin; size_t orow; };
__device__ __forceinline__ ConvUnit conv_decode(unsigned char* ws, int cu, int ch) {
    ConvUnit u;
    if (cu < MP / 16) { const int b = cu >> 9, t0 = (cu & 511) * 16; u.ub = (const bf16_t*)(ws + WS_UP) + ((size_t)(b * TP) + t0 - HIST) * CC + ch; u.jmin = HIST - t0; u.orow = (size_t)b * TP + t0; }
    else { const int b = cu - MP / 16; u.ub = (const bf16_t*)(ws + WS_US) + ((size_t)(b * USROWS)) * CC + ch; u.jmin = 0; u.orow = (size_t)MP + b * TS; }
    return u;
}
__device__ __forceinline__ void conv_phase(const Args& a, LAS unsigned char* lds, int tid, int first, int G) {
    asm volatile("" : "+v"(tid));
    unsigned char* ws = a.ws;
    const int ch = tid, wave = tid >> 6, lane = tid & 63;
    if (first >= CONV_UNITS) return;
    const float* wdw = a.in[13] + ch;
    float w[CW];
#pragma unroll
    for (int j = 0; j < CW; ++j) w[j] = wdw[j * CC];
    const float bias = a.in[14][ch];
    const f32x4 gc0 = *(const f32x4*)(a.in[15] + 4 * lane), gc1 = *(const f32x4*)(a.in[15] + 256 + 4 * lane);
    const f32x4 bc0 = *(const f32x4*)(a.in[16] + 4 * lane), bc1 = *(const f32x4*)(a.in[16] + 256 + 4 * lane);
    ConvUnit cur = conv_decode(ws, first, ch);
    bf16_t xr[HIST + 16];
#pragma unroll
    for (int j = 0; j < HIST + 16; ++j) { const int jc = j > cur.jmin ? j : cur.jmin; xr[j] = cur.ub[(size_t)jc * CC]; }
    int par = 0;
    for (int cu = first; cu < CONV_UNITS; cu += G, par ^= 1) {
        const int jmin = cur.jmin; const size_t orow = cur.orow;
        float acc[16];
#pragma unroll
        for (int i = 0; i < 16; ++i) acc[i] = bias;
#pragma unroll
        for (int j = 0; j < HIST + 16; ++j) {
            const float xv = (j >= jmin) ? bf2f(xr[j]) : 0.f;
#pragma unroll
            for (int i = 0; i < 16; ++i) { if (j - i >= 0 && j - i < CW) acc[i] += xv * w[j - i]; }
        }
        __builtin_amdgcn_sched_barrier(0);
        { const int nu = cu + G < CONV_UNITS ? cu + G : cu;
          cur = conv_decode(ws, nu, ch);
#pragma unroll
          for (int j = 0; j < HIST + 16; ++j) { const int jc = j > cur.jmin ? j : cur.jmin; xr[j] = cur.ub[(size_t)jc * CC]; } }
        __builtin_amdgcn_sched_barrier(0);
        LAS float* yb = (LAS float*)lds + par * (16 * CC);
#pragma unroll
        for (int i = 0; i < 16; ++i) yb[i * CC + ch] = acc[i];
        __syncthreads();
        bf16_t* MIX = (bf16_t*)(ws + WS_MIX) + orow * D;
        {
            const int tok = 2 * wave;
            f32x4 v0 = *(const LAS f32x4*)(yb + tok * CC + 4 * lane), v1 = *(const LAS f32x4*)(yb + tok * CC + 256 + 4 * lane);
            f32x4 z0 = *(const LAS f32x4*)(yb + (tok + 1) * CC + 4 * lane), z1 = *(const LAS f32x4*)(yb + (tok + 1) * CC + 256 + 4 * lane);
            float sa = (v0[0] + v0[1]) + (v0[2] + v0[3]) + (v1[0] + v1[1]) + (v1[2] + v1[3]);
            float sb = (z0[0] + z0[1]) + (z0[2] + z0[3]) + (z1[0] + z1[1]) + (z1[2] + z1[3]);
            wave_sum2(sa, sb);
            const float ma = sa * (1.0f / CC), mb = sb * (1.0f / CC);
            v0 = v0 - ma; v1 = v1 - ma; z0 = z0 - mb; z1 = z1 - mb;
            float qa = (v0[0] * v0[0] + v0[1] * v0[1]) + (v0[2] * v0[2] + v0[3] * v0[3]) + (v1[0] * v1[0] + v1[1] * v1[1]) + (v1[2] * v1[2] + v1[3] * v1[3]);
            float qb = (z0[0] * z0[0] + z0[1] * z0[1]) + (z0[2] * z0[2] + z0[3] * z0[3]) + (z1[0] * z1[0] + z1[1] * z1[1]) + (z1[2] * z1[2] + z1[3] * z1[3]);
            wave_sum2(qa, qb);
            const float ra = rsqrtf(qa * (1.0f / CC) + EPS), rb = rsqrtf(qb * (1.0f / CC) + EPS);
            v0 = v0 * ra * gc0 + bc0; v1 = v1 * ra * gc1 + bc1; z0 = z0 * rb * gc0 + bc0; z1 = z1 * rb * gc1 + bc1;
            u32x2 o0, o1, p0, p1;
            o0.x = cvt_pk_bf16(silu_f(v0[0]), silu_f(v0[1])); o0.y = cvt_pk_bf16(silu_f(v0[2]), silu_f(v0[3]));
            o1.x = cvt_pk_bf16(silu_f(v1[0]), silu_f(v1[1])); o1.y = cvt_pk_bf16(silu_f(v1[2]), silu_f(v1[3]));
            p0.x = cvt_pk_bf16(silu_f(z0[0]), silu_f(z0[1])); p0.y = cvt_pk_bf16(silu_f(z0[2]), silu_f(z0[3]));
            p1.x = cvt_pk_bf16(silu_f(z1[0]), silu_f(z1[1])); p1.y = cvt_pk_bf16(silu_f(z1[2]), silu_f(z1[3]));
            *(u32x2*)(MIX + (size_t)tok * D + 4 * lane) = o0; *(u32x2*)(MIX + (size_t)tok * D + 256 + 4 * lane) = o1;
            *(u32x2*)(MIX + (size_t)(tok + 1) * D + 4 * lane) = p0; *(u32x2*)(MIX + (size_t)(tok + 1) * D + 256 + 4 * lane) = p1;
        }
    }
    __syncthreads();
}

#define XB_TMO      128
#define XB_XCNT(j)  (256  + 64 * (j))
#define XB_XSUB(j)  (1280 + 64 * (j))
#define XB_XGEN(j)  (2304 + 64 * (j))
#define XB_TOP      3328
#define XB_TOPGEN   3392
#define XCD_BAR_WORDS 3456
#define XB_SPIN_CAP (1u << 18)
__device__ __forceinline__ unsigned xb_ld(unsigned* p)              { return __hip_atomic_load(p, __ATOMIC_RELAXED, __HIP_MEMORY_SCOPE_AGENT); }
__device__ __forceinline__ unsigned xb_add(unsigned* p, unsigned v) { return __hip_atomic_fetch_add(p, v, __ATOMIC_RELAXED, __HIP_MEMORY_SCOPE_AGENT); }
__device__ __forceinline__ unsigned xb_xcc_id() { return (unsigned)__builtin_amdgcn_s_getreg((3 << 11) | 20) & 0xFu; }
#define XB_SPIN(cond, bar) do { unsigned _sp = 0; while (cond) { __builtin_amdgcn_s_sleep(1); \
    if ((++_sp & 255u) == 0u) { if (xb_ld(&(bar)[XB_TMO])) break; if (_sp > XB_SPIN_CAP) { atomicAdd(&(bar)[XB_TMO], 1u); break; } } } } while (0)
struct XcdBarrier { unsigned* bar; unsigned x; volatile LAS unsigned* st; };
__device__ __forceinline__ XcdBarrier xcd_barrier_post(unsigned* bar, volatile LAS unsigned* st) {
    XcdBarrier b; b.bar = bar; b.x = xb_xcc_id(); b.st = st;
    if (threadIdx.x == 0) (void)xb_add(&bar[XB_XCNT(b.x)], 1u);
    return b;
}
__device__ __forceinline__ void xcd_barrier_complete(unsigned* bar, unsigned x, unsigned& nloc, unsigned& nx) {
    const unsigned G = gridDim.x * gridDim.y * gridDim.z;
    unsigned sum, cnt, mine, sp = 0u;
    for (;;) {
        sum = 0u; cnt = 0u; mine = 0u;
#pragma unroll
        for (unsigned j = 0; j < 16; ++j) { const unsigned c = xb_ld(&bar[XB_XCNT(j)]); sum += c; cnt += (c > 0u) ? 1u : 0u; mine = (j == x) ? c : mine; }
        if (sum == G) break;
        __builtin_amdgcn_s_sleep(1);
        if ((++sp & 255u) == 0u) { if (xb_ld(&bar[XB_TMO])) break; if (sp > XB_SPIN_CAP) { atomicAdd(&bar[XB_TMO], 1u); break; } }
    }
    nloc = mine > 0u ? mine : 1u; nx = cnt > 0u ? cnt : 1u;
}
__device__ __forceinline__ void xcd_barrier(const XcdBarrier& b) {
    asm volatile("s_waitcnt vmcnt(0)" ::: "memory");
    __syncthreads();
    if (threadIdx.x == 0) {
        unsigned* bar = b.bar;
        __builtin_amdgcn_s_waitcnt(0);
        unsigned nloc = b.st[0], nx = b.st[1];
        if (nloc == 0u) { xcd_barrier_complete(bar, b.x, nloc, nx); b.st[0] = nloc; b.st[1] = nx; }
        const unsigned old = xb_add(&bar[XB_XSUB(b.x)], 1u);
        const unsigned gen = old / nloc;
        if (old + 1u == (gen + 1u) * nloc) {
            __builtin_amdgcn_fence(__ATOMIC_RELEASE, "agent");
            asm volatile("s_waitcnt vmcnt(0)" ::: "memory");
            const unsigned og = xb_add(&bar[XB_TOP], 1u);
            const unsigned tg = og / nx;
            if (og + 1u == (tg + 1u) * nx) xb_add(&bar[XB_TOPGEN], 1u);
            else XB_SPIN(xb_ld(&bar[XB_TOPGEN]) == tg, bar);
            __builtin_amdgcn_fence(__ATOMIC_ACQUIRE, "agent");
            xb_add(&bar[XB_XGEN(b.x)], 1u);
            asm volatile("s_waitcnt vmcnt(0)" ::: "memory");
        } else {
            XB_SPIN(xb_ld(&bar[XB_XGEN(b.x)]) == gen, bar);
            __builtin_amdgcn_fence(__ATOMIC_ACQUIRE, "agent");
            asm volatile("s_waitcnt vmcnt(0)" ::: "memory");
        }
    }
    __syncthreads();
}
constexpr int MISC_OFF = 151552;
constexpr size_t CTL_ZERO_BYTES = 65536;
constexpr int CW_BAR = 4096;

__global__ void __launch_bounds__(512, 2) hymba_fwd(Args a) {
    extern __shared__ __attribute__((aligned(16))) unsigned char lds_raw[];
    LAS unsigned char* lds = (LAS unsigned char*)lds_raw;
    unsigned char* ws = a.ws;
    const int tid = threadIdx.x, lane = tid & 63, wave = __builtin_amdgcn_readfirstlane(tid >> 6);
    const int G = gridDim.x, bid = blockIdx.x;
    for (int u = tid; u < (LDS_BYTES - MISC_OFF) / 4; u += 512) ((LAS unsigned*)(lds + MISC_OFF))[u] = 0u;
    __syncthreads();
    const XcdBarrier bar = xcd_barrier_post((unsigned*)ws + CW_BAR, (volatile LAS unsigned*)(lds + MISC_OFF) + 8);
#define GRID_BAR() xcd_barrier(bar)

    bf16_t* AB = (bf16_t*)(ws + WS_AB); bf16_t* ACT = (bf16_t*)(ws + WS_ACT);
    float* ssq0 = (float*)(ws + WS_SSQ0); float* ssq1 = (float*)(ws + WS_SSQ1); float* ssq2 = (float*)(ws + WS_SSQ2);

#ifndef PROBE_DUP
#define PROBE_DUP -1
#endif
#ifndef PHASE_MASK
#define PHASE_MASK 0xff
#endif
#define REPS(k) if (PHASE_MASK & (1 << (k))) for (int rep_ = 0; rep_ < ((PROBE_DUP == (k)) ? 2 : 1); ++rep_)
    REPS(0) { p0_prologue(a, lds); GRID_BAR(); }
    REPS(1) {
    { pg8::Gemm g{(const bf16_t*)(ws + WS_A8), (const bf16_t*)(ws + WS_W1Q), MP, NUP, D / 2}; pg8::StaticOrder S; S.init(MP, NUP, G, bid);
      EpiSwigluI8 E{ACT, (const float*)(ws + WS_RS), (const float*)(ws + WS_CS1), lds};
      for (int pass = 0; pass < 2; ++pass) { if (((pass ^ (bid >> 6)) & 1) == 0) { pg8::gemm_phase<EpiSwigluI8, pg8::StaticOrder, true, true, true>(lds, g, S, E); } else { small_gemm<1, 4, true>((const bf16_t*)(ws + WS_A8), (const bf16_t*)(ws + WS_W1Q), NUP, D / 2, E, lds, bid, G, wave, lane); } } }
    GRID_BAR(); }
    REPS(2) {
    { pg8::Gemm g{ACT, (const bf16_t*)(ws + WS_W2T), MP, D, FF}; pg8::StaticOrder S; S.init(MP, D, G, bid);
      EpiResid<0> E{a.in[0], a.in[1], nullptr, AB, ssq1, 0.5f};
      for (int pass = 0; pass < 2; ++pass) { if (((pass ^ (bid >> 6)) & 1) == 0) { pg8::gemm_phase<EpiResid<0>, pg8::StaticOrder, true, true>(lds, g, S, E); } else { small_gemm<8, 2, false>(ACT, (const bf16_t*)(ws + WS_W2T), D, FF, E, lds, bid, G, wave, lane); } } }
    GRID_BAR(); }
    REPS(3) {
    { pg8::Gemm g{AB, (const bf16_t*)(ws + WS_WINT), MP, NIN, D}; pg8::StaticOrder S; S.init(MP, NIN, G, bid);
      EpiInProj E{ws, a.in[10], a.in[11], a.out, lds};
      pg8::gemm_phase<EpiInProj, pg8::StaticOrder, true, true>(lds, g, S, E);
      small_gemm<1, 4, false>(AB, (const bf16_t*)(ws + WS_WINT), NIN, D, E, lds, G - 1 - bid, G, wave, lane, 2);
      if (rep_ == 0 && bid >= G / 2) { int ln = lane; asm volatile("" : "+v"(ln));
        weights_convert(a, lds, NITEMS_EARLY + I_UP, NITEMS, (bid - G / 2) * 8 + wave, (G - G / 2) * 8, wave, ln);
        __syncthreads();
        for (int nb = bid - G / 2; nb < NUP / 32; nb += G - G / 2) w8_strip(a.in[19], a.in[18], (signed char*)(ws + WS_W3Q), (float*)(ws + WS_CS3), nb, lds, wave, ln); } }
    GRID_BAR(); }
    REPS(4) {
#ifndef PROBE_P4SUB
#define PROBE_P4SUB 0
#endif
    if (!(rep_ == 1 && PROBE_P4SUB == 2)) attn_phase(a, lds, tid, bid, G);
    if (!(rep_ == 1 && PROBE_P4SUB == 1)) conv_phase(a, lds, tid, G - 1 - bid, G);
    GRID_BAR(); }
    REPS(5) {
    { pg8::Gemm g{(const bf16_t*)(ws + WS_MIX), (const bf16_t*)(ws + WS_WOT), MP, D, D}; pg8::StaticOrder S; S.init(MP, D, G, bid);
      EpiResid<1> E{nullptr, nullptr, nullptr, AB, ssq2, 1.0f};
      for (int pass = 0; pass < 2; ++pass) { if (((pass ^ (bid >> 6)) & 1) == 0) { pg8::gemm_phase<EpiResid<1>, pg8::StaticOrder, true, true>(lds, g, S, E); } else { small_gemm<8, 2, false>((const bf16_t*)(ws + WS_MIX), (const bf16_t*)(ws + WS_WOT), D, D, E, lds, bid, G, wave, lane); } } }
    GRID_BAR(); }
    { const int gw = bid * 8 + wave, NGW = G * 8; int ln = lane; asm volatile("" : "+v"(ln));
      for (int m0 = gw * 4; m0 < M; m0 += NGW * 4) q8_rows<4>(ws, ssq2, m0, ln);
      GRID_BAR(); }
    REPS(6) {
    { pg8::Gemm g{(const bf16_t*)(ws + WS_A8), (const bf16_t*)(ws + WS_W3Q), MP, NUP, D / 2}; pg8::StaticOrder S; S.init(MP, NUP, G, bid);
      EpiSwigluI8 E{ACT, (const float*)(ws + WS_RS), (const float*)(ws + WS_CS3), lds};
      for (int pass = 0; pass < 2; ++pass) { if (((pass ^ (bid >> 6)) & 1) == 0) { pg8::gemm_phase<EpiSwigluI8, pg8::StaticOrder, true, true, true>(lds, g, S, E); } else { small_gemm<1, 4, true>((const bf16_t*)(ws + WS_A8), (const bf16_t*)(ws + WS_W3Q), NUP, D / 2, E, lds, bid, G, wave, lane); } } }
    GRID_BAR(); }
    REPS(7) { pg8::Gemm g{ACT, (const bf16_t*)(ws + WS_W4T), MP, D, FF}; pg8::StaticOrder S; S.init(MP, D, G, bid);
      EpiResid<2> E{nullptr, nullptr, a.out, AB, nullptr, 0.5f};
      for (int pass = 0; pass < 2; ++pass) { if (((pass ^ (bid >> 6)) & 1) == 0) { pg8::gemm_phase<EpiResid<2>, pg8::StaticOrder, true, true>(lds, g, S, E); } else { small_gemm<8, 2, false>(ACT, (const bf16_t*)(ws + WS_W4T), D, FF, E, lds, bid, G, wave, lane); } } }
}

extern "C" void kernel_launch(void* const* d_in, const int* in_sizes, int n_in, void* d_out, int out_size, void* d_ws, size_t ws_size, hipStream_t stream) {
    static int grid = 0;
    if (grid == 0) {
        if (n_in != 21 || (size_t)out_size != O_END || ws_size < WS_END) { fprintf(stderr, "kernel_launch: unexpected shapes: n_in %d out %d ws %zu (need %zu)\n", n_in, out_size, ws_size, (size_t)WS_END); grid = -1; return; }
        int dev = 0, cus = 0, per_cu = 0;
        (void)hipGetDevice(&dev);
        (void)hipDeviceGetAttribute(&cus, hipDeviceAttributeMultiprocessorCount, dev);
        if (cus != 256) fprintf(stderr, "kernel_launch: note: built for a 256-CU device (one workgroup per CU), this device reports %d\n", cus);
        if (hipFuncSetAttribute((const void*)hymba_fwd, hipFuncAttributeMaxDynamicSharedMemorySize, LDS_BYTES) != hipSuccess) { fprintf(stderr, "kernel_launch: hipFuncSetAttribute failed\n"); grid = -1; return; }
        if (hipOccupancyMaxActiveBlocksPerMultiprocessor(&per_cu, (const void*)hymba_fwd, 512, LDS_BYTES) != hipSuccess || per_cu < 1) { fprintf(stderr, "kernel_launch: occupancy query failed (%d)\n", per_cu); grid = -1; (void)hipGetLastError(); return; }
        grid = cus;
    }
    if (grid < 0) return;
    Args a{};
    for (int i = 0; i < 21; ++i) a.in[i] = (const float*)d_in[i];
    a.out = (float*)d_out; a.ws = (unsigned char*)d_ws;
    for (int i = 0; i < 8; ++i) a.inv[i] = powf(500000.0f, -(float)i / 8.0f);
    if (hipMemsetAsync(d_ws, 0, CTL_ZERO_BYTES, stream) != hipSuccess) { fprintf(stderr, "kernel_launch: memset failed\n"); return; }
    hipLaunchKernelGGL(hymba_fwd, dim3(grid), dim3(512), LDS_BYTES, stream, a);
    const hipError_t e = hipPeekAtLastError();
    if (e != hipSuccess) fprintf(stderr, "kernel_launch: launch failed: %s (grid %d)\n", hipGetErrorString(e), grid);
}
```

Before: 1.176 ms.

## Use buffer-load-to-LDS staging and overlap next tile prefetch with GEMM epilogue

The GEMM staging path now uses buffer_load...lds through inline asm with 32-bit SGPR offsets in place of global_load_lds with 64-bit pointers. Epilogues now declare a per-type NST count, which lets the first k-iteration of the next tile relax its vmcnt wait and issue one extra A-stage early, so the epilogue's own loads overlap with the next tile's prefetch. Lane and tid are recomputed via mbcnt and Args are reloaded per phase, which is meant to cut VGPR and SGPR pressure. The risk is subtle wait-count hazards in the relaxed first iteration and reliance on fragile inline asm.

```diff
diff --git a/kernel.hip b/kernel.hip
--- a/kernel.hip
+++ b/kernel.hip
@@ -80,10 +80,15 @@
     asm volatile("s_nop 1\n\tv_permlane32_swap_b32 %0, %1" : "+v"(a), "+v"(b));
     return fmaxf(a, b);
 }
-__device__ __forceinline__ float wave_sum(float v) {
-#pragma unroll
-    for (int o = 1; o < 64; o <<= 1) v += __shfl_xor(v, o);
+__device__ __forceinline__ float dpp_max8(float v) {
+    v = fmaxf(v, __builtin_bit_cast(float, __builtin_amdgcn_update_dpp(0, __builtin_bit_cast(int, v), 0xB1, 0xF, 0xF, true)));
+    v = fmaxf(v, __builtin_bit_cast(float, __builtin_amdgcn_update_dpp(0, __builtin_bit_cast(int, v), 0x4E, 0xF, 0xF, true)));
+    v = fmaxf(v, __builtin_bit_cast(float, __builtin_amdgcn_update_dpp(0, __builtin_bit_cast(int, v), 0x141, 0xF, 0xF, true)));
     return v;
+}
+__device__ __forceinline__ float dpp_max16(float v) {
+    v = dpp_max8(v);
+    return fmaxf(v, __builtin_bit_cast(float, __builtin_amdgcn_update_dpp(0, __builtin_bit_cast(int, v), 0x140, 0xF, 0xF, true)));
 }
 __device__ __forceinline__ float dpp_row_sum(float v) {
     v += __builtin_bit_cast(float, __builtin_amdgcn_update_dpp(0, __builtin_bit_cast(int, v), 0xB1, 0xF, 0xF, true));
@@ -103,6 +108,7 @@
     return rsqrtf(((s.x + s.y) + (s.z + s.w)) * (1.0f / D) + EPS);
 }
 
+__device__ __forceinline__ int lane_now() { int l; asm volatile("v_mbcnt_lo_u32_b32 %0, -1, 0\n\tv_mbcnt_hi_u32_b32 %0, -1, %0" : "=v"(l)); return l; }
 namespace pg8 {
 constexpr int BM = 256, BK = 64, HALF = 128, HTB = HALF * BK * 2, STAGE_BYTES = 8 * HTB, NXCD = 8, WGM = 8;
 __host__ __device__ __forceinline__ int lds_byte(int r, int c) { const int st = (r >> 4) * 2 + (c >> 5), rr = r & 15, cc = c & 31, ob = rr * 64 + cc * 2; return st * 1024 + (ob ^ (((ob >> 9) & 1) << 5)); }
@@ -130,35 +136,61 @@
 template <bool I8> struct AccT { typedef f32x4 type; };
 template <> struct AccT<true> { typedef i32x4 type; };
 template <class Epi, class Sched, bool ALIGN_EPI, bool SP2, bool I8 = false>
-__device__ __forceinline__ void gemm_phase(LAS unsigned char* lds, const Gemm g, const Sched& S, const Epi& E) {
-    int tid = threadIdx.x; asm volatile("" : "+v"(tid));
-    const int wid = __builtin_amdgcn_readfirstlane(tid >> 6), lane = tid & 63, wr = wid >> 2, wc = wid & 3, fr = lane & 15, fq = lane >> 4;
+__device__ __forceinline__ void gemm_phase(LAS unsigned char* lds, const Gemm g, const Sched& S, const Epi& E, int wave_) {
+    static_assert(ALIGN_EPI && SP2, "only the aligned-epilogue, two-MFMA-cluster schedule is kept");
+    const int tid = wave_ * 64 + lane_now();
+    const int wid = wave_, lane = tid & 63, wr = wid >> 2, wc = wid & 3, fr = lane & 15, fq = lane >> 4;
     const int K = g.K, nt = K / BK;
-    unsigned voffA[2], voffB[2];
-#pragma unroll
-    for (int i = 0; i < 2; ++i) { int R, C; stage_rc(tid * 16 + i * 8192, R, C); const int Rb = Epi::PERM ? ((R & ~31) + perm32(R & 31)) : R;
-        voffA[i] = (unsigned)(R * K + C) * 2u; voffB[i] = (unsigned)(Rb * K + C) * 2u; }
-    const size_t kstep = (size_t)(BK * 2);
-    const size_t hstep = (size_t)HALF * K * 2;
-    const size_t tstep = 2 * hstep;
-    const unsigned ldsw = (unsigned)wid * 1024u;
+    unsigned voffA, voffB;
+    { int R, C; stage_rc(tid * 16, R, C); const int Rb = Epi::PERM ? ((R & ~31) + perm32(R & 31)) : R; voffA = (unsigned)(R * K + C) * 2u; voffB = (unsigned)(Rb * K + C) * 2u; }
+    const __amdgpu_buffer_rsrc_t srdA = __builtin_amdgcn_make_buffer_rsrc((void*)g.A, (short)0, -1, 0x00020000);
+    const __amdgpu_buffer_rsrc_t srdB = __builtin_amdgcn_make_buffer_rsrc((void*)g.Bt, (short)0, -1, 0x00020000);
+    const unsigned kstep = BK * 2u, hstep = (unsigned)HALF * (unsigned)K * 2u, tstep = 2u * hstep, pstep = 64u * (unsigned)K * 2u;
+    const unsigned ldsb = (unsigned)(size_t)lds + (unsigned)wid * 1024u;
     const int aoff = lds_byte(wr * 64 + fr, fq * 8), boff = lds_byte(wc * 32 + fr, fq * 8);
 #define PG8_SA(b, h) (((b) * 2 + (h)) * HTB)
 #define PG8_SB(b, h) ((4 + (b) * 2 + (h)) * HTB)
-#define PG8_STAGE(bufoff, gbase, voff) do { _Pragma("unroll") for (int _i = 0; _i < 2; ++_i) \
-        __builtin_amdgcn_global_load_lds((const unsigned*)((const char*)(gbase) + (voff)[_i]), (LAS unsigned*)(lds + (bufoff) + ldsw + _i * 8192), 16, 0, 0); } while (0)
+#define PG8_STAGE(bufoff, srd, soff, voff) do { _Pragma("unroll") for (int _i = 0; _i < 2; ++_i) \
+        asm volatile("s_add_u32 m0, %0, %4\n\ts_nop 0\n\tbuffer_load_dwordx4 %1, %2, %3 offen lds" :: "s"(ldsb), "v"(voff), "s"(srd), "s"((soff) + _i * pstep), "n"((bufoff) + _i * 8192) : "m0", "scc", "memory"); } while (0)
+#define PG8_STA(b, h, soff) PG8_STAGE(PG8_SA(b, h), srdA, soff, voffA)
+#define PG8_STB(b, h, soff) PG8_STAGE(PG8_SB(b, h), srdB, soff, voffB)
 #define PG8_LDA(dst, b, h) do { _Pragma("unroll") for (int m = 0; m < 4; ++m) _Pragma("unroll") for (int k = 0; k < 2; ++k) dst[m][k] = *(const LAS bf16x8*)(lds + PG8_SA(b, h) + aoff + m * 2048 + k * 1024); } while (0)
 #define PG8_LDB(dst, b, h) do { _Pragma("unroll") for (int n = 0; n < 2; ++n) _Pragma("unroll") for (int k = 0; k < 2; ++k) dst[n][k] = *(const LAS bf16x8*)(lds + PG8_SB(b, h) + boff + n * 2048 + k * 1024); } while (0)
 #define PG8_MMA(ai, bj, At, Bt) do { __builtin_amdgcn_s_setprio(1); _Pragma("unroll") for (int m = 0; m < 4; ++m) _Pragma("unroll") for (int n = 0; n < 2; ++n) _Pragma("unroll") for (int k = 0; k < 2; ++k) \
         acc[ai][bj][m][n] = mma16(Bt[n][k], At[m][k], acc[ai][bj][m][n]); __builtin_amdgcn_s_setprio(0); } while (0)
-#define PG8_WAIT_V(n) asm volatile("s_waitcnt vmcnt(" #n ")" ::: "memory")
+#define PG8_MMAZ(ai, bj, At, Bt) do { __builtin_amdgcn_s_setprio(1); _Pragma("unroll") for (int m = 0; m < 4; ++m) _Pragma("unroll") for (int n = 0; n < 2; ++n) { \
+        acc[ai][bj][m][n] = mma16(Bt[n][0], At[m][0], acc_t{}); acc[ai][bj][m][n] = mma16(Bt[n][1], At[m][1], acc[ai][bj][m][n]); } __builtin_amdgcn_s_setprio(0); } while (0)
+#define PG8_WAIT_V(n) asm volatile("s_waitcnt vmcnt(%0)" :: "n"(n) : "memory")
 #define PG8_WAIT_L(n) asm volatile("s_waitcnt lgkmcnt(" #n ")" ::: "memory")
 #define PG8_BAR __builtin_amdgcn_s_barrier()
 #define PG8_SCHED __builtin_amdgcn_sched_barrier(0)
+#ifndef PG8_RELAX
+#define PG8_RELAX 1
+#endif
+#define PG8_WAIT_R(relaxed, nst) do { if (relaxed) PG8_WAIT_V(8 + PG8_RELAX * (nst)); else PG8_WAIT_V(8); } while (0)
+#define PG8_TRIP(first, relaxed, nst) do { \
+            PG8_LDB(B0, 0, 0); PG8_LDB(B1, 0, 1); PG8_SCHED; PG8_LDA(At, 0, 0); if (!(first)) PG8_STA(1, 1, a1 + hstep); \
+            PG8_WAIT_R(relaxed, nst); PG8_WAIT_L(0); PG8_BAR; PG8_MMA(0, 0, At, B0); PG8_MMA(0, 1, At, B1); PG8_BAR; PG8_SCHED; \
+            PG8_LDA(At, 0, 1); PG8_STB(0, 0, b2); PG8_STB(0, 1, b2 + hstep); PG8_STA(0, 0, a2); \
+            PG8_WAIT_R(relaxed, nst); PG8_WAIT_L(0); PG8_BAR; PG8_MMA(1, 0, At, B0); PG8_MMA(1, 1, At, B1); PG8_BAR; PG8_SCHED; \
+            PG8_LDB(B0, 1, 0); PG8_LDB(B1, 1, 1); PG8_SCHED; PG8_LDA(At, 1, 0); PG8_STA(0, 1, a2 + hstep); \
+            PG8_WAIT_R(relaxed, nst); PG8_WAIT_L(0); PG8_BAR; PG8_MMA(0, 0, At, B0); PG8_MMA(0, 1, At, B1); PG8_BAR; PG8_SCHED; \
+            PG8_LDA(At, 1, 1); PG8_STB(1, 0, b3); PG8_STB(1, 1, b3 + hstep); PG8_STA(1, 0, a3); \
+            PG8_WAIT_V(8); PG8_WAIT_L(0); PG8_BAR; PG8_MMA(1, 0, At, B0); PG8_MMA(1, 1, At, B1); PG8_BAR; PG8_SCHED; } while (0)
+    constexpr bool EARLY = Epi::NST > 0;
     Unit cur, nxt; int ui = 0;
     if (!S.next(0, cur)) return;
     typedef typename AccT<I8>::type acc_t;
     acc_t acc[2][2][4][2];
+    bf16x8 At[4][2], B0[2][2], B1[2][2];
+    unsigned cA = (unsigned)cur.pm * tstep, cB = (unsigned)cur.pn * tstep;
+    S.a_ready(cur);
+    PG8_STB(0, 0, cB); PG8_STB(0, 1, cB + hstep); PG8_STA(0, 0, cA); PG8_STA(0, 1, cA + hstep);
+    if (wr == 1) PG8_BAR;
+    PG8_WAIT_V(2); PG8_BAR;
+    PG8_STB(1, 0, cB + kstep); PG8_STA(1, 0, cA + kstep); PG8_STB(1, 1, cB + hstep + kstep);
+    if constexpr (EARLY) { PG8_STA(1, 1, cA + hstep + kstep); PG8_WAIT_V(8); } else { PG8_WAIT_V(6); }
+    PG8_BAR;
 #pragma unroll
     for (int a = 0; a < 2; ++a)
 #pragma unroll
@@ -167,61 +199,20 @@
             for (int m = 0; m < 4; ++m)
 #pragma unroll
                 for (int n = 0; n < 2; ++n) acc[a][b][m][n] = acc_t{};
-    bf16x8 At[4][2], B0[2][2], B1[2][2];
-    const char* cA = (const char*)g.A + (size_t)cur.pm * tstep; const char* cB = (const char*)g.Bt + (size_t)cur.pn * tstep;
-    S.a_ready(cur);
-    if constexpr (SP2) {
-        PG8_STAGE(PG8_SB(0, 0), cB, voffB); PG8_STAGE(PG8_SB(0, 1), cB + hstep, voffB); PG8_STAGE(PG8_SA(0, 0), cA, voffA); PG8_STAGE(PG8_SA(0, 1), cA + hstep, voffA);
-        if (wr == 1) PG8_BAR;
-        PG8_WAIT_V(2); PG8_BAR;
-        PG8_STAGE(PG8_SB(1, 0), cB + kstep, voffB); PG8_STAGE(PG8_SA(1, 0), cA + kstep, voffA); PG8_STAGE(PG8_SB(1, 1), cB + hstep + kstep, voffB);
-        PG8_WAIT_V(6); PG8_BAR;
-    } else {
-        PG8_STAGE(PG8_SB(0, 0), cB, voffB); PG8_STAGE(PG8_SA(0, 0), cA, voffA); PG8_STAGE(PG8_SB(0, 1), cB + hstep, voffB); PG8_STAGE(PG8_SA(0, 1), cA + hstep, voffA);
-        if (wr == 1) PG8_BAR;
-        PG8_WAIT_V(4); PG8_BAR;
-        PG8_STAGE(PG8_SB(1, 0), cB + kstep, voffB); PG8_STAGE(PG8_SA(1, 0), cA + kstep, voffA); PG8_STAGE(PG8_SB(1, 1), cB + hstep + kstep, voffB);
-        PG8_WAIT_V(6); PG8_BAR;
-    }
     for (;;) {
         const bool has_next = S.next(ui + 1, nxt);
-        const char* nA = has_next ? (const char*)g.A + (size_t)nxt.pm * tstep : cA; const char* nB = has_next ? (const char*)g.Bt + (size_t)nxt.pn * tstep : cB;
+        const unsigned nA = has_next ? (unsigned)nxt.pm * tstep : cA, nB = has_next ? (unsigned)nxt.pn * tstep : cB;
         for (int t = 0; t < nt; t += 2) {
-            const bool last = (t == nt - 2);
-            const char* a1 = cA + (size_t)(t + 1) * kstep;
-            const char* a2 = last ? nA : cA + (size_t)(t + 2) * kstep; const char* b2 = last ? nB : cB + (size_t)(t + 2) * kstep;
-            const char* a3 = a2 + kstep; const char* b3 = b2 + kstep;
+            const bool last = (t == nt - 2), first = EARLY && (t == 0), relaxed = first && ui > 0;
+            const unsigned a1 = cA + (unsigned)(t + 1) * kstep;
+            const unsigned a2 = last ? nA : cA + (unsigned)(t + 2) * kstep, b2 = last ? nB : cB + (unsigned)(t + 2) * kstep;
+            const unsigned a3 = a2 + kstep, b3 = b2 + kstep;
             if (last && has_next) S.a_ready(nxt);
             if (last) E.prefetch(cur, wid, lane, lds);
-            if constexpr (SP2) {
-            PG8_LDB(B0, 0, 0); PG8_LDB(B1, 0, 1); PG8_SCHED; PG8_LDA(At, 0, 0); PG8_STAGE(PG8_SA(1, 1), a1 + hstep, voffA);
-            PG8_WAIT_V(8); PG8_WAIT_L(0); PG8_BAR; PG8_MMA(0, 0, At, B0); PG8_MMA(0, 1, At, B1); PG8_BAR; PG8_SCHED;
-            PG8_LDA(At, 0, 1); PG8_STAGE(PG8_SB(0, 0), b2, voffB); PG8_STAGE(PG8_SB(0, 1), b2 + hstep, voffB); PG8_STAGE(PG8_SA(0, 0), a2, voffA);
-            PG8_WAIT_V(8); PG8_WAIT_L(0); PG8_BAR; PG8_MMA(1, 0, At, B0); PG8_MMA(1, 1, At, B1); PG8_BAR; PG8_SCHED;
-            PG8_LDB(B0, 1, 0); PG8_LDB(B1, 1, 1); PG8_SCHED; PG8_LDA(At, 1, 0); PG8_STAGE(PG8_SA(0, 1), a2 + hstep, voffA);
-            PG8_WAIT_V(8); PG8_WAIT_L(0); PG8_BAR; PG8_MMA(0, 0, At, B0); PG8_MMA(0, 1, At, B1); PG8_BAR; PG8_SCHED;
-            PG8_LDA(At, 1, 1); PG8_STAGE(PG8_SB(1, 0), b3, voffB); PG8_STAGE(PG8_SB(1, 1), b3 + hstep, voffB); PG8_STAGE(PG8_SA(1, 0), a3, voffA);
-            PG8_WAIT_V(8); PG8_WAIT_L(0); PG8_BAR; PG8_MMA(1, 0, At, B0); PG8_MMA(1, 1, At, B1); PG8_BAR; PG8_SCHED;
-            } else {
-            PG8_LDB(B0, 0, 0); PG8_SCHED; PG8_LDA(At, 0, 0); PG8_STAGE(PG8_SA(1, 1), a1 + hstep, voffA);
-            PG8_WAIT_L(8); PG8_BAR; PG8_WAIT_L(0); PG8_MMA(0, 0, At, B0); PG8_BAR; PG8_SCHED;
-            PG8_LDB(B1, 0, 1); PG8_STAGE(PG8_SB(0, 0), b2, voffB);
-            PG8_BAR; PG8_WAIT_L(0); PG8_MMA(0, 1, At, B1); PG8_BAR;
-            PG8_LDA(At, 0, 1); PG8_STAGE(PG8_SA(0, 0), a2, voffA);
-            PG8_BAR; PG8_WAIT_L(0); PG8_MMA(1, 0, At, B0); PG8_BAR; PG8_SCHED;
-            PG8_STAGE(PG8_SB(0, 1), b2 + hstep, voffB);
-            PG8_WAIT_V(6); PG8_BAR; PG8_MMA(1, 1, At, B1); PG8_BAR;
-            PG8_LDB(B0, 1, 0); PG8_SCHED; PG8_LDA(At, 1, 0); PG8_STAGE(PG8_SA(0, 1), a2 + hstep, voffA);
-            PG8_WAIT_L(8); PG8_BAR; PG8_WAIT_L(0); PG8_MMA(0, 0, At, B0); PG8_BAR; PG8_SCHED;
-            PG8_LDB(B1, 1, 1); PG8_STAGE(PG8_SB(1, 0), b3, voffB);
-            PG8_BAR; PG8_WAIT_L(0); PG8_MMA(0, 1, At, B1); PG8_BAR;
-            PG8_LDA(At, 1, 1); PG8_STAGE(PG8_SA(1, 0), a3, voffA);
-            PG8_BAR; PG8_WAIT_L(0); PG8_MMA(1, 0, At, B0); PG8_BAR; PG8_SCHED;
-            PG8_STAGE(PG8_SB(1, 1), b3 + hstep, voffB);
-            PG8_WAIT_V(6); PG8_BAR; PG8_MMA(1, 1, At, B1); PG8_BAR;
-            }
-        }
-        if constexpr (ALIGN_EPI) { if (wr == 0) PG8_BAR; }
+            PG8_TRIP(first, relaxed, Epi::NST);
+        }
+        if constexpr (EARLY) PG8_STA(1, 1, nA + kstep + hstep);
+        if (wr == 0) PG8_BAR;
         E(acc, cur, wr, wc, fr, fq); S.done(cur);
         if (!has_next) break;
 #pragma unroll
@@ -233,17 +224,21 @@
 #pragma unroll
                     for (int n = 0; n < 2; ++n) acc[a][b][m][n] = acc_t{};
         cur = nxt; cA = nA; cB = nB; ++ui;
-        if constexpr (ALIGN_EPI) { if (wr == 1) PG8_BAR; }
+        if (wr == 1) PG8_BAR;
     }
     PG8_WAIT_V(0);
-    if constexpr (!ALIGN_EPI) { if (wr == 0) PG8_BAR; }
     PG8_BAR;
 #undef PG8_SA
 #undef PG8_SB
 #undef PG8_STAGE
+#undef PG8_STA
+#undef PG8_STB
 #undef PG8_LDA
 #undef PG8_LDB
 #undef PG8_MMA
+#undef PG8_MMAZ
+#undef PG8_TRIP
+#undef PG8_WAIT_R
 #undef PG8_WAIT_V
 #undef PG8_WAIT_L
 #undef PG8_BAR
@@ -254,7 +249,7 @@
 typedef const f32x4 (&AccRef)[2][2][4][2];
 #define EPI_BIG_CALL() \
     __device__ __forceinline__ void operator()(AccRef acc, const pg8::Unit& u, int wr, int wc, int fr, int fq) const { \
-        asm volatile("" : "+v"(fr), "+v"(fq));     \
+        { const int l_ = lane_now(); fr = l_ & 15; fq = (l_ >> 4) & 3; }     \
         const int row0 = u.pm * 256 + wr * 64 + fr; \
         _Pragma("unroll") for (int gq = 0; gq < 8 / PF; ++gq) { \
             Pre p[PF]; \
@@ -272,12 +267,13 @@
 }
 
 __device__ __forceinline__ void ssq_prefetch(const float* ssq, int pm, int wid, int lane, LAS unsigned char* lds) {
+    asm volatile("" : "+v"(lane));
 #pragma unroll
     for (int i = 0; i < 2; ++i)
         __builtin_amdgcn_global_load_lds((const unsigned*)(ssq + ((size_t)pm * 256 + wid * 32 + i * 16) * 16 + lane * 4), (LAS unsigned*)(lds + SSQ_LDS_OFF + (wid * 32 + i * 16) * 64), 16, 0, 0);
 }
 struct EpiSwiglu {
-    static constexpr bool PERM = true; static constexpr int PF = 8;
+    static constexpr bool PERM = true; static constexpr int PF = 8; static constexpr int NST = 8;
     bf16_t* O; const float* ssq; LAS unsigned char* lds;
     struct Pre { f32x4 q; };
     __device__ __forceinline__ Pre pre(int r, int pn, int wc, int fq) const { Pre p; p.q = ssq_quarter(ssq, r, fq); return p; }
@@ -296,11 +292,12 @@
 };
 
 struct EpiSwigluI8 {
-    static constexpr bool PERM = true;
+    static constexpr bool PERM = true; static constexpr int NST = 8;
     bf16_t* O; const float* rs; const float* cs; LAS unsigned char* lds;
     struct Pre { float sa; };
     __device__ __forceinline__ Pre pre(int r, int pn, int wc, int fq) const { Pre p; p.sa = rs[r]; return p; }
     __device__ __forceinline__ void prefetch(const pg8::Unit& u, int wid, int lane, LAS unsigned char* l) const {
+        asm volatile("" : "+v"(lane));
         if (wid == 0) __builtin_amdgcn_global_load_lds((const unsigned*)(rs + (size_t)u.pm * 256 + lane * 4), (LAS unsigned*)(l + SSQ_LDS_OFF), 16, 0, 0);
         if (wid == 1) __builtin_amdgcn_global_load_lds((const unsigned*)(cs + (size_t)u.pn * 256 + lane * 4), (LAS unsigned*)(l + SSQ_LDS_OFF + 1024), 16, 0, 0);
     }
@@ -318,7 +315,7 @@
         emit(c00, c01, c10, c11, p.sa, *(const f32x4*)cp, *(const f32x4*)(cp + 4), *(const f32x4*)(cp + 128), *(const f32x4*)(cp + 132), r, pn, wc, fq);
     }
     template <class AccTy> __device__ __forceinline__ void operator()(const AccTy (&acc)[2][2][4][2], const pg8::Unit& u, int wr, int wc, int fr, int fq) const {
-        { int l_ = threadIdx.x; asm volatile("" : "+v"(l_)); fr = l_ & 15; fq = (l_ >> 4) & 3; }
+        { const int l_ = lane_now(); fr = l_ & 15; fq = (l_ >> 4) & 3; }
         const int row0 = u.pm * 256 + wr * 64 + fr;
         LAS const float* lr = (LAS const float*)(lds + SSQ_LDS_OFF); LAS const float* lc = lr + 256 + wc * 32 + 8 * fq;
         const f32x4 w00 = *(LAS const f32x4*)lc, w01 = *(LAS const f32x4*)(lc + 4), w10 = *(LAS const f32x4*)(lc + 128), w11 = *(LAS const f32x4*)(lc + 132);
@@ -334,6 +331,7 @@
 
 template <int MODE> struct EpiResid {
     static constexpr bool PERM = true; static constexpr int PF = (MODE == 0) ? 2 : 4;
+    static constexpr int NST = (MODE == 2) ? 16 : (MODE == 1) ? 8 : 4;
     const float* resP; const float* resS;
     float* out; bf16_t* xb; float* ssq; float scale;
     struct Pre { f32x4 r00, r01, r10, r11; u32x4 a, b; };
@@ -375,7 +373,7 @@
 };
 
 struct EpiInProj {
-    static constexpr bool PERM = true; static constexpr int PF = 1;
+    static constexpr bool PERM = true; static constexpr int PF = 1; static constexpr int NST = 0;
     unsigned char* ws; const float* gq; const float* gk; float* out; LAS unsigned char* lds;
     struct Pre { f32x4 q; };
     __device__ __forceinline__ Pre pre(int r, int pn, int wc, int fq) const { Pre p; p.q = ssq_quarter((const float*)(ws + WS_SSQ1), r, fq); return p; }
@@ -412,7 +410,7 @@
             v00 = v00 * hn * g00; v01 = v01 * hn * g01; v10 = v10 * hn * g10; v11 = v11 * hn * g11;
             f32x4 p0, p1;
 #pragma unroll
-            for (int j = 0; j < 4; ++j) { p0[j] = __shfl_xor(v00[j], 16); p1[j] = __shfl_xor(v01[j], 16); }
+            for (int j = 0; j < 4; ++j) { p0[j] = __shfl_xor(v00[j], 16); p1[j] = __shfl_xor(v01[j], 16);     }
             if (fq < 2) {
                 const f32x2* rp = (const f32x2*)(ws + WS_ROPE) + (size_t)pos * 8;
                 const float sg = (fq == 0) ? -1.0f : 1.0f;
@@ -561,11 +559,19 @@
 }
 
 struct Args { const float* in[21]; float* out; unsigned char* ws; float inv[8]; };
+typedef const __attribute__((address_space(4))) Args& ArgsRef;
+__device__ __forceinline__ const __attribute__((address_space(4))) Args* args_now() {
+#if defined(__HIP_DEVICE_COMPILE__)
+    auto p = (const __attribute__((address_space(4))) Args*)__builtin_amdgcn_kernarg_segment_ptr(); asm volatile("" : "+s"(p)); return p;
+#else
+    return nullptr;
+#endif
+}
 
 constexpr int I_UP = (D / 64) * (NUP / 32), I_DN = (FF / 64) * (D / 32), I_IN = (D / 64) * (NIN / 32), I_O = (D / 64) * (D / 32);
 constexpr int NITEMS = 2 * I_UP + 2 * I_DN + I_IN + I_O;
 constexpr int NITEMS_EARLY = I_UP + I_DN + I_IN + I_O;
-__device__ __forceinline__ TItem p0_decode(const Args& a, int it) {
+__device__ __forceinline__ TItem p0_decode(ArgsRef a, int it) {
     unsigned char* ws = a.ws; int r = it < NITEMS ? it : NITEMS - 1; TItem t;
     if (r < I_UP) { const int nblk = NUP / 32, kb = r / nblk, nb = r % nblk; t = TItem{a.in[6], a.in[5], (bf16_t*)(ws + WS_W1T), NUP, src_up(nb), D, nb * 32, kb * 64}; return t; } r -= I_UP;
     if (r < I_DN) { const int nblk = D / 32, kb = r / nblk, nb = r % nblk; t = TItem{a.in[7], nullptr, (bf16_t*)(ws + WS_W2T), D, nb * 32, FF, nb * 32, kb * 64}; return t; } r -= I_DN;
@@ -574,7 +580,7 @@
     if (r < I_UP) { const int nblk = NUP / 32, kb = r / nblk, nb = r % nblk; t = TItem{a.in[19], a.in[18], (bf16_t*)(ws + WS_W3T), NUP, src_up(nb), D, nb * 32, kb * 64}; return t; } r -= I_UP;
     { const int nblk = D / 32, kb = r / nblk, nb = r % nblk; t = TItem{a.in[20], nullptr, (bf16_t*)(ws + WS_W4T), D, nb * 32, FF, nb * 32, kb * 64}; return t; }
 }
-__device__ __forceinline__ void weights_convert(const Args& a, LAS unsigned char* lds, int it0, int it1, int gw, int NGW, int wave, int lane) {
+__device__ __forceinline__ void weights_convert(ArgsRef a, LAS unsigned char* lds, int it0, int it1, int gw, int NGW, int wave, int lane) {
     LAS float* scr = (LAS float*)(lds + wave * 16896);
     for (int it = it0 + gw; it < it1; it += 2 * NGW) {
         const TItem t0 = p0_decode(a, it), t1 = p0_decode(a, it + NGW < it1 ? it + NGW : it);
@@ -609,7 +615,7 @@
         for (int h = 0; h < 2; ++h)
 #pragma unroll
             for (int i = 0; i < 8; ++i) m = fmaxf(m, fabsf(val[h][j][i]));
-        m = fmaxf(m, __shfl_xor(m, 1)); m = fmaxf(m, __shfl_xor(m, 2)); m = fmaxf(m, __shfl_xor(m, 4));
+        m = dpp_max8(m);
         mx[j] = m; }
     if (c == 0) {
 #pragma unroll
@@ -646,7 +652,7 @@
         float m = 0.f;
 #pragma unroll
         for (int i = 0; i < 16; ++i) m = fmaxf(m, fabsf(v[i]));
-        m = fmaxf(m, __shfl_xor(m, 1)); m = fmaxf(m, __shfl_xor(m, 2)); m = fmaxf(m, __shfl_xor(m, 4)); m = fmaxf(m, __shfl_xor(m, 8)); m = max_rows4(m);
+        m = dpp_max16(m); m = max_rows4(m);
         const float inv = m > 0.f ? 127.0f / m : 0.f;
         unsigned p[4];
 #pragma unroll
@@ -659,7 +665,7 @@
         if (lane == 0) RS[m0 + q] = m > 0.f ? m * (1.0f / 127.0f) : 1.0f;
     }
 }
-template <int NR> __device__ __forceinline__ void x_rows(const Args& a, int m0, int lane) {
+template <int NR> __device__ __forceinline__ void x_rows(ArgsRef a, int m0, int lane) {
     bf16_t* AB = (bf16_t*)(a.ws + WS_AB); float* ssq0 = (float*)(a.ws + WS_SSQ0);
     f32x4 v[NR][4];
 #pragma unroll
@@ -685,7 +691,7 @@
         if (lane < 16) ssq0[(size_t)m * 16 + lane] = (lane == 0) ? t[q] : 0.f; }
 }
 
-template <int NR> __device__ __forceinline__ void xq8_rows(const Args& a, int m0, int lane) {
+template <int NR> __device__ __forceinline__ void xq8_rows(ArgsRef a, int m0, int lane) {
     signed char* A8 = (signed char*)(a.ws + WS_A8); float* RS = (float*)(a.ws + WS_RS);
     f32x4 v[NR][4];
 #pragma unroll
@@ -706,7 +712,7 @@
     for (int q = 0; q < NR; q += 2) wave_sum2(t[q], t[q + 1]);
 #pragma unroll
     for (int q = 0; q < NR; ++q) { const int m = m0 + q;
-        float mx = mxv[q]; mx = fmaxf(mx, __shfl_xor(mx, 1)); mx = fmaxf(mx, __shfl_xor(mx, 2)); mx = fmaxf(mx, __shfl_xor(mx, 4)); mx = fmaxf(mx, __shfl_xor(mx, 8)); mx = max_rows4(mx);
+        float mx = mxv[q]; mx = dpp_max16(mx); mx = max_rows4(mx);
         const float rstd = rsqrtf(t[q] * (1.0f / D) + EPS), inv = mx > 0.f ? 127.0f / mx : 0.f;
         unsigned* o4 = (unsigned*)(A8 + (size_t)m * D) + lane;
 #pragma unroll
@@ -715,8 +721,8 @@
         if (lane == 0) RS[m] = mx > 0.f ? mx * rstd * (1.0f / 127.0f) : 1.0f; }
 }
 
-__device__ __forceinline__ void p0_prologue(const Args& a, LAS unsigned char* lds) {
-    int tid = threadIdx.x; asm volatile("" : "+v"(tid));
+__device__ __forceinline__ void p0_prologue(ArgsRef a, LAS unsigned char* lds, int wave_) {
+    const int tid = wave_ * 64 + lane_now();
     const int lane = tid & 63, wave = tid >> 6;
     const int gw = blockIdx.x * 8 + wave, NGW = gridDim.x * 8;
     unsigned char* ws = a.ws;
@@ -857,7 +863,7 @@
     }
 }
 
-__device__ __forceinline__ void attn_phase(const Args& a, LAS unsigned char* lds, int tid, int first, int G) {
+__device__ __forceinline__ void attn_phase(ArgsRef a, LAS unsigned char* lds, int tid, int first, int G) {
     asm volatile("" : "+v"(tid));
     unsigned char* ws = a.ws;
     const int lane = tid & 63, wave = __builtin_amdgcn_readfirstlane(tid >> 6), fr = lane & 15, g = lane >> 4;
@@ -898,7 +904,7 @@
     else { const int b = cu - MP / 16; u.ub = (const bf16_t*)(ws + WS_US) + ((size_t)(b * USROWS)) * CC + ch; u.jmin = 0; u.orow = (size_t)MP + b * TS; }
     return u;
 }
-__device__ __forceinline__ void conv_phase(const Args& a, LAS unsigned char* lds, int tid, int first, int G) {
+__device__ __forceinline__ void conv_phase(ArgsRef a, LAS unsigned char* lds, int tid, int first, int G) {
     asm volatile("" : "+v"(tid));
     unsigned char* ws = a.ws;
     const int ch = tid, wave = tid >> 6, lane = tid & 63;
@@ -977,9 +983,9 @@
 #define XB_SPIN(cond, bar) do { unsigned _sp = 0; while (cond) { __builtin_amdgcn_s_sleep(1); \
     if ((++_sp & 255u) == 0u) { if (xb_ld(&(bar)[XB_TMO])) break; if (_sp > XB_SPIN_CAP) { atomicAdd(&(bar)[XB_TMO], 1u); break; } } } } while (0)
 struct XcdBarrier { unsigned* bar; unsigned x; volatile LAS unsigned* st; };
-__device__ __forceinline__ XcdBarrier xcd_barrier_post(unsigned* bar, volatile LAS unsigned* st) {
-    XcdBarrier b; b.bar = bar; b.x = xb_xcc_id(); b.st = st;
-    if (threadIdx.x == 0) (void)xb_add(&bar[XB_XCNT(b.x)], 1u);
+__device__ __forceinline__ XcdBarrier xcd_barrier_post(unsigned* bar, volatile LAS unsigned* st, int wave_) {
+    XcdBarrier b; b.bar = bar; b.x = (unsigned)__builtin_amdgcn_readfirstlane((int)xb_xcc_id()); b.st = st;
+    if (wave_ == 0 && lane_now() == 0) (void)xb_add(&bar[XB_XCNT(b.x)], 1u);
     return b;
 }
 __device__ __forceinline__ void xcd_barrier_complete(unsigned* bar, unsigned x, unsigned& nloc, unsigned& nx) {
@@ -995,15 +1001,15 @@
     }
     nloc = mine > 0u ? mine : 1u; nx = cnt > 0u ? cnt : 1u;
 }
-__device__ __forceinline__ void xcd_barrier(const XcdBarrier& b) {
+__device__ __forceinline__ void xcd_barrier(const XcdBarrier& b, int wave_) {
     asm volatile("s_waitcnt vmcnt(0)" ::: "memory");
     __syncthreads();
-    if (threadIdx.x == 0) {
-        unsigned* bar = b.bar;
+    if (wave_ == 0 && lane_now() == 0) {
+        unsigned* bar = b.bar; unsigned bx = b.x; asm volatile("" : "+s"(bx));
         __builtin_amdgcn_s_waitcnt(0);
         unsigned nloc = b.st[0], nx = b.st[1];
-        if (nloc == 0u) { xcd_barrier_complete(bar, b.x, nloc, nx); b.st[0] = nloc; b.st[1] = nx; }
-        const unsigned old = xb_add(&bar[XB_XSUB(b.x)], 1u);
+        if (nloc == 0u) { xcd_barrier_complete(bar, bx, nloc, nx); b.st[0] = nloc; b.st[1] = nx; }
+        const unsigned old = xb_add(&bar[XB_XSUB(bx)], 1u);
         const unsigned gen = old / nloc;
         if (old + 1u == (gen + 1u) * nloc) {
             __builtin_amdgcn_fence(__ATOMIC_RELEASE, "agent");
@@ -1013,10 +1019,10 @@
             if (og + 1u == (tg + 1u) * nx) xb_add(&bar[XB_TOPGEN], 1u);
             else XB_SPIN(xb_ld(&bar[XB_TOPGEN]) == tg, bar);
             __builtin_amdgcn_fence(__ATOMIC_ACQUIRE, "agent");
-            xb_add(&bar[XB_XGEN(b.x)], 1u);
+            xb_add(&bar[XB_XGEN(bx)], 1u);
             asm volatile("s_waitcnt vmcnt(0)" ::: "memory");
         } else {
-            XB_SPIN(xb_ld(&bar[XB_XGEN(b.x)]) == gen, bar);
+            XB_SPIN(xb_ld(&bar[XB_XGEN(bx)]) == gen, bar);
             __builtin_amdgcn_fence(__ATOMIC_ACQUIRE, "agent");
             asm volatile("s_waitcnt vmcnt(0)" ::: "memory");
         }
@@ -1027,16 +1033,18 @@
 constexpr size_t CTL_ZERO_BYTES = 65536;
 constexpr int CW_BAR = 4096;
 
-__global__ void __launch_bounds__(512, 2) hymba_fwd(Args a) {
+__global__ void __launch_bounds__(512, 2) hymba_fwd(Args a_) {
     extern __shared__ __attribute__((aligned(16))) unsigned char lds_raw[];
     LAS unsigned char* lds = (LAS unsigned char*)lds_raw;
-    unsigned char* ws = a.ws;
-    const int tid = threadIdx.x, lane = tid & 63, wave = __builtin_amdgcn_readfirstlane(tid >> 6);
+    unsigned char* ws = a_.ws;
+    const int wave = __builtin_amdgcn_readfirstlane((int)threadIdx.x >> 6);
+#define lane lane_now()
+#define tid (wave * 64 + lane_now())
     const int G = gridDim.x, bid = blockIdx.x;
-    for (int u = tid; u < (LDS_BYTES - MISC_OFF) / 4; u += 512) ((LAS unsigned*)(lds + MISC_OFF))[u] = 0u;
+    for (int u = wave * 64 + lane_now(); u < (LDS_BYTES - MISC_OFF) / 4; u += 512) ((LAS unsigned*)(lds + MISC_OFF))[u] = 0u;
     __syncthreads();
-    const XcdBarrier bar = xcd_barrier_post((unsigned*)ws + CW_BAR, (volatile LAS unsigned*)(lds + MISC_OFF) + 8);
-#define GRID_BAR() xcd_barrier(bar)
+    const XcdBarrier bar = xcd_barrier_post((unsigned*)ws + CW_BAR, (volatile LAS unsigned*)(lds + MISC_OFF) + 8, wave);
+#define GRID_BAR() xcd_barrier(bar, wave)
 
     bf16_t* AB = (bf16_t*)(ws + WS_AB); bf16_t* ACT = (bf16_t*)(ws + WS_ACT);
     float* ssq0 = (float*)(ws + WS_SSQ0); float* ssq1 = (float*)(ws + WS_SSQ1); float* ssq2 = (float*)(ws + WS_SSQ2);
@@ -1048,22 +1056,26 @@
 #define PHASE_MASK 0xff
 #endif
 #define REPS(k) if (PHASE_MASK & (1 << (k))) for (int rep_ = 0; rep_ < ((PROBE_DUP == (k)) ? 2 : 1); ++rep_)
-    REPS(0) { p0_prologue(a, lds); GRID_BAR(); }
+#define ARGS_HERE() ArgsRef a = *args_now()
+    REPS(0) { ARGS_HERE(); p0_prologue(a, lds, wave); GRID_BAR(); }
     REPS(1) {
-    { pg8::Gemm g{(const bf16_t*)(ws + WS_A8), (const bf16_t*)(ws + WS_W1Q), MP, NUP, D / 2}; pg8::StaticOrder S; S.init(MP, NUP, G, bid);
+    { int bs_ = bid, gs_ = G; asm volatile("" : "+s"(bs_), "+s"(gs_));
+      pg8::Gemm g{(const bf16_t*)(ws + WS_A8), (const bf16_t*)(ws + WS_W1Q), MP, NUP, D / 2}; pg8::StaticOrder S; S.init(MP, NUP, gs_, bs_);
       EpiSwigluI8 E{ACT, (const float*)(ws + WS_RS), (const float*)(ws + WS_CS1), lds};
-      for (int pass = 0; pass < 2; ++pass) { if (((pass ^ (bid >> 6)) & 1) == 0) { pg8::gemm_phase<EpiSwigluI8, pg8::StaticOrder, true, true, true>(lds, g, S, E); } else { small_gemm<1, 4, true>((const bf16_t*)(ws + WS_A8), (const bf16_t*)(ws + WS_W1Q), NUP, D / 2, E, lds, bid, G, wave, lane); } } }
+      for (int pass = 0; pass < 2; ++pass) { if (((pass ^ (bs_ >> 6)) & 1) == 0) { pg8::gemm_phase<EpiSwigluI8, pg8::StaticOrder, true, true, true>(lds, g, S, E, wave); } else { small_gemm<1, 4, true>((const bf16_t*)(ws + WS_A8), (const bf16_t*)(ws + WS_W1Q), NUP, D / 2, E, lds, bs_, gs_, wave, lane); } } }
     GRID_BAR(); }
     REPS(2) {
-    { pg8::Gemm g{ACT, (const bf16_t*)(ws + WS_W2T), MP, D, FF}; pg8::StaticOrder S; S.init(MP, D, G, bid);
-      EpiResid<0> E{a.in[0], a.in[1], nullptr, AB, ssq1, 0.5f};
-      for (int pass = 0; pass < 2; ++pass) { if (((pass ^ (bid >> 6)) & 1) == 0) { pg8::gemm_phase<EpiResid<0>, pg8::StaticOrder, true, true>(lds, g, S, E); } else { small_gemm<8, 2, false>(ACT, (const bf16_t*)(ws + WS_W2T), D, FF, E, lds, bid, G, wave, lane); } } }
+    { int bs_ = bid, gs_ = G; asm volatile("" : "+s"(bs_), "+s"(gs_));
+      pg8::Gemm g{ACT, (const bf16_t*)(ws + WS_W2T), MP, D, FF}; pg8::StaticOrder S; S.init(MP, D, gs_, bs_);
+      ARGS_HERE(); EpiResid<0> E{a.in[0], a.in[1], nullptr, AB, ssq1, 0.5f};
+      for (int pass = 0; pass < 2; ++pass) { if (((pass ^ (bs_ >> 6)) & 1) == 0) { pg8::gemm_phase<EpiResid<0>, pg8::StaticOrder, true, true>(lds, g, S, E, wave); } else { small_gemm<8, 2, false>(ACT, (const bf16_t*)(ws + WS_W2T), D, FF, E, lds, bs_, gs_, wave, lane); } } }
     GRID_BAR(); }
     REPS(3) {
-    { pg8::Gemm g{AB, (const bf16_t*)(ws + WS_WINT), MP, NIN, D}; pg8::StaticOrder S; S.init(MP, NIN, G, bid);
-      EpiInProj E{ws, a.in[10], a.in[11], a.out, lds};
-      pg8::gemm_phase<EpiInProj, pg8::StaticOrder, true, true>(lds, g, S, E);
-      small_gemm<1, 4, false>(AB, (const bf16_t*)(ws + WS_WINT), NIN, D, E, lds, G - 1 - bid, G, wave, lane, 2);
+    { int bs_ = bid, gs_ = G; asm volatile("" : "+s"(bs_), "+s"(gs_));
+      pg8::Gemm g{AB, (const bf16_t*)(ws + WS_WINT), MP, NIN, D}; pg8::StaticOrder S; S.init(MP, NIN, gs_, bs_);
+      ARGS_HERE(); EpiInProj E{ws, a.in[10], a.in[11], a.out, lds};
+      pg8::gemm_phase<EpiInProj, pg8::StaticOrder, true, true>(lds, g, S, E, wave);
+      small_gemm<1, 4, false>(AB, (const bf16_t*)(ws + WS_WINT), NIN, D, E, lds, gs_ - 1 - bs_, gs_, wave, lane, 2);
       if (rep_ == 0 && bid >= G / 2) { int ln = lane; asm volatile("" : "+v"(ln));
         weights_convert(a, lds, NITEMS_EARLY + I_UP, NITEMS, (bid - G / 2) * 8 + wave, (G - G / 2) * 8, wave, ln);
         __syncthreads();
@@ -1073,26 +1085,32 @@
 #ifndef PROBE_P4SUB
 #define PROBE_P4SUB 0
 #endif
+    ARGS_HERE();
     if (!(rep_ == 1 && PROBE_P4SUB == 2)) attn_phase(a, lds, tid, bid, G);
     if (!(rep_ == 1 && PROBE_P4SUB == 1)) conv_phase(a, lds, tid, G - 1 - bid, G);
     GRID_BAR(); }
     REPS(5) {
-    { pg8::Gemm g{(const bf16_t*)(ws + WS_MIX), (const bf16_t*)(ws + WS_WOT), MP, D, D}; pg8::StaticOrder S; S.init(MP, D, G, bid);
+    { int bs_ = bid, gs_ = G; asm volatile("" : "+s"(bs_), "+s"(gs_));
+      pg8::Gemm g{(const bf16_t*)(ws + WS_MIX), (const bf16_t*)(ws + WS_WOT), MP, D, D}; pg8::StaticOrder S; S.init(MP, D, gs_, bs_);
       EpiResid<1> E{nullptr, nullptr, nullptr, AB, ssq2, 1.0f};
-      for (int pass = 0; pass < 2; ++pass) { if (((pass ^ (bid >> 6)) & 1) == 0) { pg8::gemm_phase<EpiResid<1>, pg8::StaticOrder, true, true>(lds, g, S, E); } else { small_gemm<8, 2, false>((const bf16_t*)(ws + WS_MIX), (const bf16_t*)(ws + WS_WOT), D, D, E, lds, bid, G, wave, lane); } } }
+      for (int pass = 0; pass < 2; ++pass) { if (((pass ^ (bs_ >> 6)) & 1) == 0) { pg8::gemm_phase<EpiResid<1>, pg8::StaticOrder, true, true>(lds, g, S, E, wave); } else { small_gemm<8, 2, false>((const bf16_t*)(ws + WS_MIX), (const bf16_t*)(ws + WS_WOT), D, D, E, lds, bs_, gs_, wave, lane); } } }
     GRID_BAR(); }
     { const int gw = bid * 8 + wave, NGW = G * 8; int ln = lane; asm volatile("" : "+v"(ln));
       for (int m0 = gw * 4; m0 < M; m0 += NGW * 4) q8_rows<4>(ws, ssq2, m0, ln);
       GRID_BAR(); }
     REPS(6) {
-    { pg8::Gemm g{(const bf16_t*)(ws + WS_A8), (const bf16_t*)(ws + WS_W3Q), MP, NUP, D / 2}; pg8::StaticOrder S; S.init(MP, NUP, G, bid);
+    { int bs_ = bid, gs_ = G; asm volatile("" : "+s"(bs_), "+s"(gs_));
+      pg8::Gemm g{(const bf16_t*)(ws + WS_A8), (const bf16_t*)(ws + WS_W3Q), MP, NUP, D / 2}; pg8::StaticOrder S; S.init(MP, NUP, gs_, bs_);
       EpiSwigluI8 E{ACT, (const float*)(ws + WS_RS), (const float*)(ws + WS_CS3), lds};
-      for (int pass = 0; pass < 2; ++pass) { if (((pass ^ (bid >> 6)) & 1) == 0) { pg8::gemm_phase<EpiSwigluI8, pg8::StaticOrder, true, true, true>(lds, g, S, E); } else { small_gemm<1, 4, true>((const bf16_t*)(ws + WS_A8), (const bf16_t*)(ws + WS_W3Q), NUP, D / 2, E, lds, bid, G, wave, lane); } } }
+      for (int pass = 0; pass < 2; ++pass) { if (((pass ^ (bs_ >> 6)) & 1) == 0) { pg8::gemm_phase<EpiSwigluI8, pg8::StaticOrder, true, true, true>(lds, g, S, E, wave); } else { small_gemm<1, 4, true>((const bf16_t*)(ws + WS_A8), (const bf16_t*)(ws + WS_W3Q), NUP, D / 2, E, lds, bs_, gs_, wave, lane); } } }
     GRID_BAR(); }
-    REPS(7) { pg8::Gemm g{ACT, (const bf16_t*)(ws + WS_W4T), MP, D, FF}; pg8::StaticOrder S; S.init(MP, D, G, bid);
-      EpiResid<2> E{nullptr, nullptr, a.out, AB, nullptr, 0.5f};
-      for (int pass = 0; pass < 2; ++pass) { if (((pass ^ (bid >> 6)) & 1) == 0) { pg8::gemm_phase<EpiResid<2>, pg8::StaticOrder, true, true>(lds, g, S, E); } else { small_gemm<8, 2, false>(ACT, (const bf16_t*)(ws + WS_W4T), D, FF, E, lds, bid, G, wave, lane); } } }
-}
+    REPS(7) { int bs_ = bid, gs_ = G; asm volatile("" : "+s"(bs_), "+s"(gs_));
+      pg8::Gemm g{ACT, (const bf16_t*)(ws + WS_W4T), MP, D, FF}; pg8::StaticOrder S; S.init(MP, D, gs_, bs_);
+      ARGS_HERE(); EpiResid<2> E{nullptr, nullptr, a.out, AB, nullptr, 0.5f};
+      for (int pass = 0; pass < 2; ++pass) { if (((pass ^ (bs_ >> 6)) & 1) == 0) { pg8::gemm_phase<EpiResid<2>, pg8::StaticOrder, true, true>(lds, g, S, E, wave); } else { small_gemm<8, 2, false>(ACT, (const bf16_t*)(ws + WS_W4T), D, FF, E, lds, bs_, gs_, wave, lane); } } }
+}
+#undef lane
+#undef tid
 
 extern "C" void kernel_launch(void* const* d_in, const int* in_sizes, int n_in, void* d_out, int out_size, void* d_ws, size_t ws_size, hipStream_t stream) {
     static int grid = 0;
```

Result: no change. 1.159 ms (-1.5%).
